# Performance work log

Hardware: AMD Instinct MI355X
Metric: run time of the kernel (lower is better)

Reference implementation:

```python
"""One inference step of a 2-layer hybrid recurrent decoder, run for a prompt group and a sample group that share the same weights.

Each layer (pre-norm, plain residual adds):
  h = RMSNorm(x);  z = h @ w_in   (one combined projection; its columns are split among all mixers and the merge gates)
  branch A: gated DeltaNet (width-4 causal conv + SiLU on q/k/v, L2-normed q/k, per-head decay, delta rule, gated RMSNorm)
  branch B: RWKV-7 time mixing (token shift, LoRA data-dependent decay, vector-valued generalised delta state update, group norm, bonus term, output gate)
  branch C: Griffin RG-LRU (width-4 causal conv, block-diagonal recurrence/input gates, a_t = sigmoid(L)^(8 r_t), GeLU gate branch)
  x = x + ( sum_b sigmoid(z_gate_b) * (y_b @ w_branch[b]) ) @ w_out
  x = x + relu(RMSNorm(x) @ w_up)^2 @ w_down
Final RMSNorm on the output of each group.

Inputs:
  x_prompt      (BATCH, SEQ, D_MODEL)          new sequences, positions 0..SEQ-1
  x_sample      (DEC_BATCH, DEC_SEQ, D_MODEL)  new tokens at positions PAST_LEN..PAST_LEN+DEC_SEQ-1
  state_a_S     (DEPTH, DEC_BATCH, A_HEADS, A_DK, A_DV)   gated-delta matrix state
  state_a_conv  (DEPTH, DEC_BATCH, A_CONV-1, A_CONV_CH)   last pre-conv q/k/v rows
  state_b_S     (DEPTH, DEC_BATCH, B_HEADS, B_N, B_N)     RWKV-7 state [value, key]
  state_b_shift (DEPTH, DEC_BATCH, 1, B_IN)               last pre-shift RWKV projection row
  state_c_h     (DEPTH, DEC_BATCH, C_WIDTH)               RG-LRU hidden vector
  state_c_conv  (DEPTH, DEC_BATCH, C_CONV-1, C_WIDTH)     last pre-conv RG-LRU input rows
  followed by the weights (leading DEPTH axis, except final_norm_g).

Returns the tuple
  (y_prompt (BATCH, SEQ, D_MODEL), y_sample (DEC_BATCH, DEC_SEQ, D_MODEL),
   p_a_S, p_a_conv, p_b_S, p_b_shift, p_c_h, p_c_conv,   prompt group states, layout as above with DEC_BATCH -> BATCH
   s_a_S, s_a_conv, s_b_S, s_b_shift, s_c_h, s_c_conv)   sample group updated states, layout as above
"""
import math
import jax
import jax.numpy as jnp
from jax import lax

D_MODEL = 1024
BATCH = 8
SEQ = 2048
DEPTH = 2
DEC_BATCH = 128
DEC_SEQ = 4

EPS = 1e-6
A_HEADS = D_MODEL // 256
A_DK = 128
A_DV = 128
A_QK_W = A_HEADS * A_DK
A_V_W = A_HEADS * A_DV
A_CONV = 4
A_CONV_CH = 2 * A_QK_W + A_V_W
A_CHUNK = 64
A_IN = A_CONV_CH + A_V_W + 2 * A_HEADS
B_N = 64
B_HEADS = D_MODEL // 128
B_W = B_HEADS * B_N
B_DECAY_LORA = 64
B_AAA_LORA = 64
B_GATE_LORA = 128
B_LN_EPS = 64e-5
B_IN = 3 * B_W + B_DECAY_LORA + B_AAA_LORA + B_GATE_LORA
C_WIDTH = D_MODEL // 2
C_BLOCKS = 8
C_BLOCK = C_WIDTH // C_BLOCKS
C_CONV = 4
C_POW = 8.0
C_IN = 2 * C_WIDTH
N_BRANCH = 3
BRANCH_W = A_V_W
G_IN = N_BRANCH * D_MODEL
N_IN = A_IN + B_IN + C_IN + G_IN
D_FF = 4 * D_MODEL


def split_cols(z, widths):
    out, off = [], 0
    for w in widths:
        out.append(z[..., off:off + w])
        off += w
    return out


def rmsnorm(x, g):
    xf = x.astype(jnp.float32)
    y = xf * lax.rsqrt(jnp.mean(xf * xf, axis=-1, keepdims=True) + EPS)
    return (y * g.astype(jnp.float32)).astype(x.dtype)


def l2norm(x):
    return x * lax.rsqrt(jnp.sum(x * x, axis=-1, keepdims=True) + EPS)


def causal_dwconv(x, buf, w):
    T = x.shape[1]
    width = w.shape[0]
    xp = jnp.concatenate([buf.astype(x.dtype), x], axis=1)
    y = xp[:, 0:T] * w[0]
    for j in range(1, width):
        y = y + xp[:, j:j + T] * w[j]
    return y, xp[:, T:]


def gated_delta_chunked(q, k, v, g, beta, S0):
    '''Chunked gated delta rule, exactly equal to the per-token recurrence
    S_t = exp(g_t) S_{t-1};  S_t += beta_t k_t (v_t - S_t^T k_t)^T;  o_t = S_t^T q_t.
    q,k (B,T,H,DK); v (B,T,H,DV); g, beta (B,T,H); S0 (B,H,DK,DV).'''
    Bsz, T, H, DK = q.shape
    DV = v.shape[-1]
    C = A_CHUNK
    n = -(-T // C)
    pad = n * C - T

    def padt(a):
        return jnp.pad(a, [(0, 0), (0, pad)] + [(0, 0)] * (a.ndim - 2))

    def to_chunks(a):
        a = a.reshape((Bsz, n, C) + a.shape[2:])
        return a.transpose((1, 0, 3, 2) + tuple(range(4, a.ndim)))

    q, k, v, g, beta = [to_chunks(padt(t)) for t in (q, k, v, g, beta)]
    gc = jnp.cumsum(g, axis=-1)
    idx = jnp.arange(C)
    causal = idx[:, None] >= idx[None, :]
    strict = idx[:, None] > idx[None, :]
    decay = jnp.exp(jnp.where(causal, gc[..., :, None] - gc[..., None, :], -jnp.inf))
    kb = k * beta[..., None]
    L = jnp.where(strict, jnp.einsum('nbhid,nbhjd->nbhij', kb, k) * decay, 0.0)
    A = jnp.eye(C, dtype=jnp.float32) + L
    rhs = jnp.concatenate([v * beta[..., None], kb * jnp.exp(gc)[..., None]], axis=-1)
    sol = lax.linalg.triangular_solve(A, rhs, left_side=True, lower=True, unit_diagonal=True)
    u, w = sol[..., :DV], sol[..., DV:]
    attn = jnp.einsum('nbhid,nbhjd->nbhij', q, k) * decay
    qg = q * jnp.exp(gc)[..., None]
    kdec = k * jnp.exp(gc[..., -1:] - gc)[..., None]
    glast = jnp.exp(gc[..., -1])

    def step(S, xs):
        u_c, w_c, attn_c, qg_c, kdec_c, gl_c = xs
        vnew = u_c - jnp.einsum('bhcd,bhde->bhce', w_c, S)
        o = jnp.einsum('bhcd,bhde->bhce', qg_c, S) + jnp.einsum('bhij,bhje->bhie', attn_c, vnew)
        S = S * gl_c[..., None, None] + jnp.einsum('bhcd,bhce->bhde', kdec_c, vnew)
        return S, o

    S, o = lax.scan(step, S0, (u, w, attn, qg, kdec, glast))
    o = o.transpose(1, 0, 3, 2, 4).reshape(Bsz, n * C, H, DV)[:, :T]
    return o, S


def gdn_branch(za, conv_buf, S0, p):
    Bsz, T, _ = za.shape
    f32 = jnp.float32
    qkv, z, b_raw, a_raw = split_cols(za, (A_CONV_CH, A_V_W, A_HEADS, A_HEADS))
    qkv, new_conv = causal_dwconv(qkv, conv_buf, p['a_conv_w'])
    qkv = jax.nn.silu(qkv.astype(f32))
    q, k, v = split_cols(qkv, (A_QK_W, A_QK_W, A_V_W))
    q = l2norm(q.reshape(Bsz, T, A_HEADS, A_DK)) * (A_DK ** -0.5)
    k = l2norm(k.reshape(Bsz, T, A_HEADS, A_DK))
    v = v.reshape(Bsz, T, A_HEADS, A_DV)
    beta = jax.nn.sigmoid(b_raw.astype(f32))
    g = -jnp.exp(p['a_A_log'].astype(f32)) * jax.nn.softplus(a_raw.astype(f32) + p['a_dt_bias'])
    o, S = gated_delta_chunked(q, k, v, g, beta, S0.astype(f32))
    o = o * lax.rsqrt(jnp.mean(o * o, axis=-1, keepdims=True) + EPS)
    o = o * p['a_norm_g'] * jax.nn.silu(z.astype(f32).reshape(Bsz, T, A_HEADS, A_DV))
    return o.reshape(Bsz, T, A_V_W), S, new_conv


def rwkv7_scan(r, w, k, v, kk, a, S0):
    def step(S, xs):
        r_t, w_t, k_t, v_t, kk_t, a_t = xs
        sa = jnp.einsum('bhvk,bhk->bhv', S, -kk_t)
        S = (S * w_t[:, :, None, :] + sa[..., None] * (kk_t * a_t)[:, :, None, :]
             + v_t[..., None] * k_t[:, :, None, :])
        o = jnp.einsum('bhvk,bhk->bhv', S, r_t)
        return S, o

    xs = tuple(jnp.moveaxis(t, 1, 0) for t in (r, w, k, v, kk, a))
    S, o = lax.scan(step, S0, xs)
    return jnp.moveaxis(o, 0, 1), S


def rwkv7_branch(zb, shift_buf, S0, p):
    Bsz, T, _ = zb.shape
    f32 = jnp.float32
    zb = zb.astype(f32)
    prev = jnp.concatenate([shift_buf.astype(f32), zb[:, :-1]], axis=1)
    zs = zb + (prev - zb) * p['b_mu']
    r, k, v, xw, xa, xg = split_cols(zs, (B_W, B_W, B_W, B_DECAY_LORA, B_AAA_LORA, B_GATE_LORA))
    w_log = -jax.nn.softplus(-(p['b_w0'] + jnp.tanh(xw) @ p['b_w_up'])) - 0.5
    decay = jnp.exp(-jnp.exp(w_log))
    a = jax.nn.sigmoid(p['b_a0'] + xa @ p['b_a_up'])
    g = jax.nn.sigmoid(xg) @ p['b_g_up']
    kk = k * p['b_k_k']
    k = k * (1.0 + (a - 1.0) * p['b_k_a'])
    r, k, v, kk, a, decay = [t.reshape(Bsz, T, B_HEADS, B_N) for t in (r, k, v, kk, a, decay)]
    kk = l2norm(kk)
    o, S = rwkv7_scan(r, decay, k, v, kk, a, S0.astype(f32))
    mu = jnp.mean(o, axis=-1, keepdims=True)
    var = jnp.mean(jnp.square(o - mu), axis=-1, keepdims=True)
    o = ((o - mu) * lax.rsqrt(var + B_LN_EPS)).reshape(Bsz, T, B_W) * p['b_ln_w'] + p['b_ln_b']
    bonus = jnp.sum(r * k * p['b_r_k'], axis=-1, keepdims=True) * v
    o = o + bonus.reshape(Bsz, T, B_W)
    return o * g, S, zb[:, -1:]


def diag_linear_scan(a, b, h0):
    b = b.at[:, 0].add(a[:, 0] * h0)

    def combine(lft, rgt):
        al, bl = lft
        ar, br = rgt
        return al * ar, ar * bl + br

    _, h = lax.associative_scan(combine, (a, b), axis=1)
    return h


def rglru_branch(zc, conv_buf, h0, p):
    Bsz, T, _ = zc.shape
    f32 = jnp.float32
    xb, gb = split_cols(zc, (C_WIDTH, C_WIDTH))
    xc, new_conv = causal_dwconv(xb, conv_buf, p['c_conv_w'])
    xc = (xc + p['c_conv_b']).astype(f32)
    xblk = xc.reshape(Bsz, T, C_BLOCKS, C_BLOCK)
    r = jax.nn.sigmoid(jnp.einsum('btgi,gij->btgj', xblk, p['c_wa']).reshape(Bsz, T, C_WIDTH) + p['c_ba'])
    i = jax.nn.sigmoid(jnp.einsum('btgi,gij->btgj', xblk, p['c_wx']).reshape(Bsz, T, C_WIDTH) + p['c_bx'])
    log_a = -C_POW * r * jax.nn.softplus(-p['c_L'].astype(f32))
    a = jnp.exp(log_a)
    b = jnp.sqrt(-jnp.expm1(2.0 * log_a)) * (i * xc)
    h = diag_linear_scan(a, b, h0.astype(f32))
    y = h * jax.nn.gelu(gb.astype(f32))
    return y, h[:, -1], new_conv


def hybrid_layer(x, a_S, a_conv, b_S, b_shift, c_h, c_conv, p):
    Bsz, T, _ = x.shape
    h = rmsnorm(x, p['norm1_g'])
    z = h @ p['w_in']
    za, zb, zc, zg = split_cols(z, (A_IN, B_IN, C_IN, G_IN))
    ya, a_S, a_conv = gdn_branch(za, a_conv, a_S, p)
    yb, b_S, b_shift = rwkv7_branch(zb, b_shift, b_S, p)
    yc, c_h, c_conv = rglru_branch(zc, c_conv, c_h, p)
    br = jnp.stack([ya, yb, yc], axis=2).astype(x.dtype)
    proj = jnp.einsum('btnc,ncd->btnd', br, p['w_branch'])
    gates = jax.nn.sigmoid(zg.reshape(Bsz, T, N_BRANCH, D_MODEL))
    x = x + (jnp.sum(gates * proj, axis=2) @ p['w_out']).astype(x.dtype)
    h2 = rmsnorm(x, p['norm2_g'])
    x = x + (jnp.square(jax.nn.relu(h2 @ p['w_up'])) @ p['w_down']).astype(x.dtype)
    return x, (a_S, a_conv, b_S, b_shift, c_h, c_conv)


def setup_inputs(seed: int = 0) -> dict:
    key = jax.random.key(seed)
    ks = iter(jax.random.split(key, 48))
    nrm = lambda shape, s: jax.random.normal(next(ks), shape, jnp.float32) * s
    uni = lambda shape, lo, hi: jax.random.uniform(next(ks), shape, jnp.float32, lo, hi)
    x_prompt = nrm((BATCH, SEQ, D_MODEL), 1.0)
    x_sample = nrm((DEC_BATCH, DEC_SEQ, D_MODEL), 1.0)
    state_a_S = nrm((DEPTH, DEC_BATCH, A_HEADS, A_DK, A_DV), 0.3)
    state_a_conv = nrm((DEPTH, DEC_BATCH, A_CONV - 1, A_CONV_CH), 1.0)
    state_b_S = nrm((DEPTH, DEC_BATCH, B_HEADS, B_N, B_N), 0.3)
    state_b_shift = nrm((DEPTH, DEC_BATCH, 1, B_IN), 1.0)
    state_c_h = nrm((DEPTH, DEC_BATCH, C_WIDTH), 0.5)
    state_c_conv = nrm((DEPTH, DEC_BATCH, C_CONV - 1, C_WIDTH), 1.0)
    norm1_g = 1.0 + nrm((DEPTH, D_MODEL), 0.01)
    w_in = nrm((DEPTH, D_MODEL, N_IN), D_MODEL ** -0.5)
    a_conv_w = nrm((DEPTH, A_CONV, A_CONV_CH), A_CONV ** -0.5)
    a_A_log = jnp.log(uni((DEPTH, A_HEADS), 1.0, 16.0))
    dt = jnp.exp(uni((DEPTH, A_HEADS), math.log(1e-3), math.log(1e-1)))
    a_dt_bias = dt + jnp.log(-jnp.expm1(-dt))
    a_norm_g = 1.0 + nrm((DEPTH, A_DV), 0.01)
    b_mu = uni((DEPTH, B_IN), 0.0, 1.0)
    b_w0 = uni((DEPTH, B_W), -6.0, -1.0)
    b_w_up = nrm((DEPTH, B_DECAY_LORA, B_W), 0.1 * B_DECAY_LORA ** -0.5)
    b_a0 = nrm((DEPTH, B_W), 0.1)
    b_a_up = nrm((DEPTH, B_AAA_LORA, B_W), 0.1 * B_AAA_LORA ** -0.5)
    b_g_up = nrm((DEPTH, B_GATE_LORA, B_W), B_GATE_LORA ** -0.5)
    b_k_k = 0.85 + nrm((DEPTH, B_W), 0.01)
    b_k_a = 1.0 + nrm((DEPTH, B_W), 0.01)
    b_r_k = nrm((DEPTH, B_HEADS, B_N), 0.1)
    b_ln_w = 1.0 + nrm((DEPTH, B_W), 0.01)
    b_ln_b = nrm((DEPTH, B_W), 0.01)
    c_conv_w = nrm((DEPTH, C_CONV, C_WIDTH), C_CONV ** -0.5)
    c_conv_b = nrm((DEPTH, C_WIDTH), 0.01)
    c_wa = nrm((DEPTH, C_BLOCKS, C_BLOCK, C_BLOCK), C_BLOCK ** -0.5)
    c_ba = nrm((DEPTH, C_WIDTH), 0.01)
    c_wx = nrm((DEPTH, C_BLOCKS, C_BLOCK, C_BLOCK), C_BLOCK ** -0.5)
    c_bx = nrm((DEPTH, C_WIDTH), 0.01)
    base = uni((DEPTH, C_WIDTH), 0.9, 0.999) ** (1.0 / C_POW)
    c_L = jnp.log(base) - jnp.log1p(-base)
    w_branch = nrm((DEPTH, N_BRANCH, BRANCH_W, D_MODEL), BRANCH_W ** -0.5)
    w_out = nrm((DEPTH, D_MODEL, D_MODEL), D_MODEL ** -0.5)
    norm2_g = 1.0 + nrm((DEPTH, D_MODEL), 0.01)
    w_up = nrm((DEPTH, D_MODEL, D_FF), D_MODEL ** -0.5)
    w_down = nrm((DEPTH, D_FF, D_MODEL), 0.5 * D_FF ** -0.5)
    final_norm_g = 1.0 + nrm((D_MODEL,), 0.01)
    return {'x_prompt': x_prompt, 'x_sample': x_sample,
            'state_a_S': state_a_S, 'state_a_conv': state_a_conv,
            'state_b_S': state_b_S, 'state_b_shift': state_b_shift,
            'state_c_h': state_c_h, 'state_c_conv': state_c_conv,
            'norm1_g': norm1_g, 'w_in': w_in,
            'a_conv_w': a_conv_w, 'a_A_log': a_A_log, 'a_dt_bias': a_dt_bias, 'a_norm_g': a_norm_g,
            'b_mu': b_mu, 'b_w0': b_w0, 'b_w_up': b_w_up, 'b_a0': b_a0, 'b_a_up': b_a_up,
            'b_g_up': b_g_up, 'b_k_k': b_k_k, 'b_k_a': b_k_a, 'b_r_k': b_r_k,
            'b_ln_w': b_ln_w, 'b_ln_b': b_ln_b,
            'c_conv_w': c_conv_w, 'c_conv_b': c_conv_b, 'c_wa': c_wa, 'c_ba': c_ba,
            'c_wx': c_wx, 'c_bx': c_bx, 'c_L': c_L,
            'w_branch': w_branch, 'w_out': w_out, 'norm2_g': norm2_g,
            'w_up': w_up, 'w_down': w_down, 'final_norm_g': final_norm_g}


def reference(x_prompt, x_sample, state_a_S, state_a_conv, state_b_S, state_b_shift, state_c_h, state_c_conv,
              norm1_g, w_in, a_conv_w, a_A_log, a_dt_bias, a_norm_g,
              b_mu, b_w0, b_w_up, b_a0, b_a_up, b_g_up, b_k_k, b_k_a, b_r_k, b_ln_w, b_ln_b,
              c_conv_w, c_conv_b, c_wa, c_ba, c_wx, c_bx, c_L,
              w_branch, w_out, norm2_g, w_up, w_down, final_norm_g):
    f32 = jnp.float32
    xp, xs = x_prompt, x_sample
    Bp = x_prompt.shape[0]
    p_new = [[] for _ in range(6)]
    s_new = [[] for _ in range(6)]
    for l in range(DEPTH):
        p = {'norm1_g': norm1_g[l], 'w_in': w_in[l],
             'a_conv_w': a_conv_w[l], 'a_A_log': a_A_log[l], 'a_dt_bias': a_dt_bias[l], 'a_norm_g': a_norm_g[l],
             'b_mu': b_mu[l], 'b_w0': b_w0[l], 'b_w_up': b_w_up[l], 'b_a0': b_a0[l], 'b_a_up': b_a_up[l],
             'b_g_up': b_g_up[l], 'b_k_k': b_k_k[l], 'b_k_a': b_k_a[l], 'b_r_k': b_r_k[l],
             'b_ln_w': b_ln_w[l], 'b_ln_b': b_ln_b[l],
             'c_conv_w': c_conv_w[l], 'c_conv_b': c_conv_b[l], 'c_wa': c_wa[l], 'c_ba': c_ba[l],
             'c_wx': c_wx[l], 'c_bx': c_bx[l], 'c_L': c_L[l],
             'w_branch': w_branch[l], 'w_out': w_out[l], 'norm2_g': norm2_g[l],
             'w_up': w_up[l], 'w_down': w_down[l]}
        xp, pst = hybrid_layer(
            xp,
            jnp.zeros((Bp, A_HEADS, A_DK, A_DV), f32),
            jnp.zeros((Bp, A_CONV - 1, A_CONV_CH), xp.dtype),
            jnp.zeros((Bp, B_HEADS, B_N, B_N), f32),
            jnp.zeros((Bp, 1, B_IN), xp.dtype),
            jnp.zeros((Bp, C_WIDTH), f32),
            jnp.zeros((Bp, C_CONV - 1, C_WIDTH), xp.dtype),
            p)
        xs, sst = hybrid_layer(xs, state_a_S[l], state_a_conv[l], state_b_S[l], state_b_shift[l],
                               state_c_h[l], state_c_conv[l], p)
        for j in range(6):
            p_new[j].append(pst[j])
            s_new[j].append(sst[j])
    y_prompt = rmsnorm(xp, final_norm_g)
    y_sample = rmsnorm(xs, final_norm_g)
    return (y_prompt, y_sample,
            jnp.stack(p_new[0]), jnp.stack(p_new[1]), jnp.stack(p_new[2]),
            jnp.stack(p_new[3]), jnp.stack(p_new[4]), jnp.stack(p_new[5]),
            jnp.stack(s_new[0]), jnp.stack(s_new[1]), jnp.stack(s_new[2]),
            jnp.stack(s_new[3]), jnp.stack(s_new[4]), jnp.stack(s_new[5]))
```

## Files before the change

### kernel.hip

```cpp
#include <hip/hip_runtime.h>
#include <cstdio>
#include <cstdint>
#include <cstddef>
#define GAS __attribute__((address_space(1)))
#define LAS __attribute__((address_space(3)))
#define CAS __attribute__((address_space(4)))
typedef unsigned short bf16;
typedef unsigned v4u __attribute__((ext_vector_type(4)));
typedef unsigned v2u __attribute__((ext_vector_type(2)));
typedef float f32x4 __attribute__((ext_vector_type(4)));
typedef float f32x2 __attribute__((ext_vector_type(2)));
typedef short bf16x8 __attribute__((ext_vector_type(8)));
typedef short bf16x4 __attribute__((ext_vector_type(4)));

constexpr int NWAVES = 8, NTHR = 512;
constexpr int D = 1024, DFF = 4096, MP = 16384, MS = 512, MROWS = MP + MS;
constexpr int SEQ = 2048, NB = 8, NSB = 128, TS = 4;
constexpr int NIN_SRC = 7944;
constexpr int NZ = 4864;
constexpr int ZA_Q = 0, ZA_K = 512, ZA_V = 1024, ZA_G = 1536, ZB_R = 2048, ZB_K = 2560, ZB_V = 3072, ZB_XW = 3584, ZB_XA = 3648, ZB_XG = 3712, ZC_X = 3840, ZC_G = 4352;
constexpr int NGATE = 3072, NWIN = NZ + NGATE;
constexpr float EPS = 1e-6f, B_LN_EPS = 64e-5f;

constexpr size_t MiB = 1u << 20;
constexpr size_t WS_CTL = 0, CTL_ZERO_BYTES = 1 * MiB;
constexpr size_t WS_WIN = 1 * MiB, WS_WBR = 17 * MiB, WS_WOUT = 20 * MiB, WS_WUP = 22 * MiB, WS_WDN = 30 * MiB, WS_MISCW = 38 * MiB;
constexpr size_t WS_XB = 39 * MiB, WS_SSQ = 72 * MiB, WS_BG = 74 * MiB, WS_HALO = 75 * MiB, WS_CSUM = 79 * MiB, WS_GL = 80 * MiB, WS_GW = 81 * MiB, WS_GATT = 97 * MiB;
constexpr size_t WS_M = 105 * MiB, WS_Z = 138 * MiB, WS_END = 295 * MiB;
static_assert(WS_Z + (size_t)MROWS * NZ * 2 <= WS_END && (size_t)MROWS * DFF * 2 <= (size_t)MROWS * NZ * 2, "ws map");
constexpr size_t MW_WSP = 0;
constexpr size_t MW_WCA = 64 * 1024;
constexpr size_t MW_WCX = 128 * 1024;
constexpr size_t HALO_A_OFF = 0;
constexpr size_t HALO_C_OFF = 3 * MiB;

constexpr int LDS_BYTES = 163840;
constexpr int MISC_OFF = LDS_BYTES - 256;

#define RLX_AGENT __ATOMIC_RELAXED, __HIP_MEMORY_SCOPE_AGENT
#define LDS_WAIT() asm volatile("s_waitcnt lgkmcnt(0)" ::: "memory")
#define VM_WAIT() asm volatile("s_waitcnt vmcnt(0)" ::: "memory")

typedef __bf16 bf16x2_t __attribute__((ext_vector_type(2)));
__device__ __forceinline__ unsigned pk2(float lo, float hi) { const f32x2 v = {lo, hi}; return __builtin_bit_cast(unsigned, __builtin_convertvector(v, bf16x2_t)); }
__device__ __forceinline__ unsigned f2bf(float f) { return pk2(f, 0.f) & 0xffffu; }
__device__ __forceinline__ float bf2f(unsigned short b) { return __builtin_bit_cast(float, ((unsigned)b) << 16); }
__device__ __forceinline__ float bflo(unsigned w) { return __builtin_bit_cast(float, w << 16); }
__device__ __forceinline__ float bfhi(unsigned w) { return __builtin_bit_cast(float, w & 0xffff0000u); }
__device__ __forceinline__ float fexp(float x) { return __expf(x); }
__device__ __forceinline__ float fsigmoid(float x) { return __builtin_amdgcn_rcpf(1.f + __expf(-x)); }
__device__ __forceinline__ float fsoftplus(float x) { return fmaxf(x, 0.f) + __logf(1.f + __expf(-fabsf(x))); }
__device__ __forceinline__ float fsilu(float x) { return x * fsigmoid(x); }
__device__ __forceinline__ float ftanh(float x) { const float e = __expf(2.f * x); return 1.f - 2.f * __builtin_amdgcn_rcpf(e + 1.f); }
__device__ __forceinline__ float fgelu(float x) { return 0.5f * x * (1.f + ftanh(0.7978845608028654f * (x + 0.044715f * x * x * x))); }
template <int CTRL> __device__ __forceinline__ float dppf(float x) { return __builtin_bit_cast(float, __builtin_amdgcn_mov_dpp(__builtin_bit_cast(int, x), CTRL, 0xf, 0xf, true)); }
__device__ __forceinline__ float sum8(float x) {
    x += dppf<0xB1>(x); x += dppf<0x4E>(x); x += dppf<0x141>(x); return x; }
__device__ __forceinline__ float sum16(float x) {
    x += dppf<0xB1>(x); x += dppf<0x4E>(x); x += dppf<0x141>(x); x += dppf<0x140>(x); return x; }
__device__ __forceinline__ float xor16f(float x) { return __builtin_bit_cast(float, __builtin_amdgcn_ds_swizzle(__builtin_bit_cast(int, x), 0x401F)); }
__device__ __forceinline__ float add_xor32(float x) {
    const auto r = __builtin_amdgcn_permlane32_swap(__builtin_bit_cast(unsigned, x), __builtin_bit_cast(unsigned, x), false, false);
    return __builtin_bit_cast(float, (unsigned)r[0]) + __builtin_bit_cast(float, (unsigned)r[1]); }
__device__ __forceinline__ float wave_sum(float v) { v = sum16(v); v += xor16f(v); return add_xor32(v); }
namespace pg8 {
#define PG8_LAS __attribute__((address_space(3)))
typedef unsigned short bf16_t;
constexpr int BM = 256, BK = 64, HALF = 128, HTB = HALF * BK * 2, STAGE_BYTES = 8 * HTB, NXCD = 8, WGM = 8;

__host__ __device__ __forceinline__ int lds_byte(int r, int c) { const int st = (r >> 4) * 2 + (c >> 5), rr = r & 15, cc = c & 31, ob = rr * 64 + cc * 2; return st * 1024 + (ob ^ (((ob >> 9) & 1) << 5)); }
__host__ __device__ __forceinline__ void stage_rc(int b, int& R, int& C) { const int st = b / 1024, sb = b % 1024, swz = sb ^ (((sb >> 9) & 1) << 5); R = (st >> 1) * 16 + swz / 64; C = (st & 1) * 32 + (swz % 64) / 2; }
__host__ __device__ __forceinline__ int perm32(int rho) { const int n = rho >> 4, i = rho & 15; return 8 * (i >> 2) + 4 * n + (i & 3); }

struct Unit { int pm, pn, aux; size_t a_off, b_off; };
struct Gemm { const bf16_t* A; int lda; const bf16_t* Bt; int K; };

struct Order {
    int nM, nN, nwg, G, c, rep;
    size_t a_tile, b_tile;
    __device__ __forceinline__ void init(int M, int N, int G_, int c_, int rep_, size_t a_tile_, size_t b_tile_) {
        nM = M / BM; nN = N / BM; nwg = nM * nN; G = G_; c = c_; rep = rep_; a_tile = a_tile_; b_tile = b_tile_;
        }
    __device__ __forceinline__ bool next(int i, Unit& u) const {
        int t = i, sub = i; if (rep == 3) { t = i / 3; sub = i - 3 * t; }
        const long L = (long)t * G + c; if (L >= nwg) return false;
        int wgid = (int)L; { const int q = nwg / NXCD, r = nwg % NXCD, xcd = wgid % NXCD, off = wgid / NXCD; wgid = (xcd < r ? xcd * (q + 1) : r * (q + 1) + (xcd - r) * q) + off; }
        const int nig = WGM * nN, gid = wgid / nig, fm = gid * WGM, gsz = (nM - fm) < WGM ? (nM - fm) : WGM;
        u.pm = fm + ((wgid % nig) % gsz); u.pn = (wgid % nig) / gsz; u.aux = sub;
        u.a_off = (size_t)u.pm * a_tile; u.b_off = (size_t)u.pn * b_tile;
        if (rep == 3) {
            u.a_off += (size_t)(3072 + 1024 * sub + (sub >> 1) * 3584); u.b_off += (size_t)sub * (1024 * 512 * 2); }
        return true;
    }
    __device__ __forceinline__ void a_ready(const Unit&) const {}
    __device__ __forceinline__ void done(const Unit&) const {}
};

__device__ __forceinline__ int gate_col(int t) { return t < 4 ? 256 * t : (t < 8 ? 2560 + 256 * (t - 4) : (t < 10 ? 1024 + 256 * (t - 8) : 3840 + 256 * (t - 10))); }
__device__ __forceinline__ unsigned cvt_pk_bf16(float lo, float hi) { const f32x2 v = {lo, hi}; return __builtin_bit_cast(unsigned, __builtin_convertvector(v, bf16x2_t)); }

__device__ __forceinline__ float row_rstd(const float* ssq, int row) {
    const f32x4* p = (const f32x4*)(ssq + (size_t)row * 16); const f32x4 a = p[0], b = p[1], c = p[2], d = p[3];
    const float s = ((a[0] + a[1]) + (a[2] + a[3])) + ((b[0] + b[1]) + (b[2] + b[3])) + ((c[0] + c[1]) + (c[2] + c[3])) + ((d[0] + d[1]) + (d[2] + d[3]));
    return __builtin_amdgcn_rsqf(s * (1.0f / 1024.0f) + 1e-6f);
}
template <int ACT> struct EpiRowScale {
    static constexpr bool PERM = true, AFTER_DRAIN = false, PREP = true;
    bf16_t* O; int ldc; const float* ssq;
    template <class Sched> __device__ __forceinline__ void prepare(PG8_LAS unsigned char* lds, const Sched& S, int tid) const {
        PG8_LAS float* tab = (PG8_LAS float*)(lds + STAGE_BYTES); Unit u;
        for (int i = 0; i < 8 && S.next(i, u); ++i) if (tid < 256) tab[i * 256 + tid] = row_rstd(ssq, u.pm * BM + tid);
        __syncthreads();
    }
    PG8_LAS unsigned char* ldsE;
    __device__ __forceinline__ void operator()(const f32x4 (&acc)[2][2][4][2], const Unit& u, int wr, int wc, int fr, int fq) const {
        const int row0 = u.pm * BM + wr * 64 + fr;
        int colt = u.pn * BM; if (ACT == 1) colt = gate_col(u.pn);
        const int col0 = colt + wc * 32 + 8 * fq;
#pragma unroll
        for (int ai = 0; ai < 2; ++ai)
#pragma unroll
            for (int m = 0; m < 4; ++m) { const int row = row0 + ai * HALF + m * 16; const float rs = ((const PG8_LAS float*)(ldsE + STAGE_BYTES))[u.aux * 256 + (row & 255)];
                bf16_t* rowp = O + (size_t)row * ldc + col0;
#pragma unroll
                for (int bj = 0; bj < 2; ++bj) { f32x4 v0 = acc[ai][bj][m][0] * rs, v1 = acc[ai][bj][m][1] * rs;
                    if (ACT == 1) {
#pragma unroll
                        for (int j = 0; j < 4; ++j) { v0[j] = __builtin_amdgcn_rcpf(1.f + __expf(-v0[j])); v1[j] = __builtin_amdgcn_rcpf(1.f + __expf(-v1[j])); } }
                    if (ACT == 2) {
#pragma unroll
                        for (int j = 0; j < 4; ++j) { const float a = fmaxf(v0[j], 0.f), b = fmaxf(v1[j], 0.f); v0[j] = a * a; v1[j] = b * b; } }
                    v4u w; w.x = cvt_pk_bf16(v0[0], v0[1]); w.y = cvt_pk_bf16(v0[2], v0[3]); w.z = cvt_pk_bf16(v1[0], v1[1]); w.w = cvt_pk_bf16(v1[2], v1[3]);
                    *(v4u*)(rowp + bj * HALF) = w; } }
    }
};
struct EpiBranch {
    static constexpr bool PERM = true, AFTER_DRAIN = false, PREP = false;
    bf16_t* Mb; const bf16_t* Zg; int ldz;
    __device__ __forceinline__ void operator()(const f32x4 (&acc)[2][2][4][2], const Unit& u, int wr, int wc, int fr, int fq) const {
        const int row0 = u.pm * BM + wr * 64 + fr; const int b = u.aux;
        const int col0 = u.pn * BM + wc * 32 + 8 * fq, g0 = gate_col(b * 4 + u.pn) + wc * 32 + 8 * fq;
#pragma unroll
        for (int ai = 0; ai < 2; ++ai)
#pragma unroll
            for (int m = 0; m < 4; ++m) { const int row = row0 + ai * HALF + m * 16;
                bf16_t* mp = Mb + (size_t)row * 1024 + col0; const bf16_t* gp = Zg + (size_t)row * ldz + g0;
                v4u gw2[2], ow2[2];
#pragma unroll
                for (int bj = 0; bj < 2; ++bj) { gw2[bj] = *(const v4u*)(gp + bj * HALF); if (b != 0) ow2[bj] = *(const v4u*)(mp + bj * HALF); }
#pragma unroll
                for (int bj = 0; bj < 2; ++bj) { const v4u gw = gw2[bj];
                    f32x4 v0 = acc[ai][bj][m][0], v1 = acc[ai][bj][m][1];
                    v0[0] *= bflo(gw.x); v0[1] *= bfhi(gw.x); v0[2] *= bflo(gw.y); v0[3] *= bfhi(gw.y);
                    v1[0] *= bflo(gw.z); v1[1] *= bfhi(gw.z); v1[2] *= bflo(gw.w); v1[3] *= bfhi(gw.w);
                    if (b != 0) { const v4u ow = ow2[bj];
                        v0[0] += bflo(ow.x); v0[1] += bfhi(ow.x); v0[2] += bflo(ow.y); v0[3] += bfhi(ow.y);
                        v1[0] += bflo(ow.z); v1[1] += bfhi(ow.z); v1[2] += bflo(ow.w); v1[3] += bfhi(ow.w); }
                    v4u w; w.x = cvt_pk_bf16(v0[0], v0[1]); w.y = cvt_pk_bf16(v0[2], v0[3]); w.z = cvt_pk_bf16(v1[0], v1[1]); w.w = cvt_pk_bf16(v1[2], v1[3]);
                    *(v4u*)(mp + bj * HALF) = w; }
                if (m & 1) asm volatile("" ::: "memory"); }
    }
};
struct EpiRes {
    static constexpr bool PERM = false, AFTER_DRAIN = false, PREP = false;
    const float* xp; const float* xs; float* out; bf16_t* xb; float* ssq;
    __device__ __forceinline__ void operator()(const f32x4 (&acc)[2][2][4][2], const Unit& u, int wr, int wc, int fr, int fq) const {
        const int row0 = u.pm * BM + wr * 64 + fr, col0 = u.pn * BM + wc * 32 + 4 * fq;
        const float* base = (u.pm < 64) ? xp + (size_t)row0 * 1024 : xs + (size_t)(row0 - 16384) * 1024;
#pragma unroll
        for (int ai = 0; ai < 2; ++ai)
#pragma unroll
            for (int m = 0; m < 4; ++m) { const size_t roff = (size_t)(ai * HALF + m * 16) * 1024 + col0; const int row = row0 + ai * HALF + m * 16;
                float ss = 0.f;
#pragma unroll
                for (int bj = 0; bj < 2; ++bj)
#pragma unroll
                    for (int n = 0; n < 2; ++n) { const f32x4 bs = *(const f32x4*)(base + roff + bj * HALF + n * 16); const f32x4 o = bs + acc[ai][bj][m][n];
                        *(f32x4*)(out + (size_t)row * 1024 + col0 + bj * HALF + n * 16) = o;
                        v2u w; w.x = cvt_pk_bf16(o[0], o[1]); w.y = cvt_pk_bf16(o[2], o[3]);
                        *(v2u*)(xb + (size_t)row * 1024 + col0 + bj * HALF + n * 16) = w;
                        ss += (o[0] * o[0] + o[1] * o[1]) + (o[2] * o[2] + o[3] * o[3]); }
                ss += xor16f(ss); ss = add_xor32(ss);
                if (fq == 0) ssq[(size_t)row * 16 + u.pn * 4 + wc] = ss;
                asm volatile("" ::: "memory"); }
    }
};

template <class Epi, class Sched, bool ALIGN_EPI = false, bool SP2 = false>
__device__ __forceinline__ void gemm_phase(PG8_LAS unsigned char* lds, const Gemm g, const Sched& S, const Epi& E) {
    int tid = threadIdx.x; asm volatile("" : "+v"(tid));
    const int wid = __builtin_amdgcn_readfirstlane(tid >> 6), lane = tid & 63, wr = wid >> 2, wc = wid & 3, fr = lane & 15, fq = lane >> 4;
    const int K = g.K, nt = K / BK, lda = g.lda;
    unsigned voffA[2], voffB[2];
#pragma unroll
    for (int i = 0; i < 2; ++i) { int R, C; stage_rc(tid * 16 + i * 8192, R, C); const int Rb = Epi::PERM ? ((R & ~31) + perm32(R & 31)) : R;
        voffA[i] = (unsigned)(R * lda + C) * 2u; voffB[i] = (unsigned)(Rb * K + C) * 2u; }
    const size_t kstep = (size_t)(BK * 2);
    const size_t hstepA = (size_t)HALF * lda * 2, hstepB = (size_t)HALF * K * 2;
    const unsigned ldsw = (unsigned)wid * 1024u;
    const int aoff = lds_byte(wr * 64 + fr, fq * 8), boff = lds_byte(wc * 32 + fr, fq * 8);
#define PG8_SA(b, h) (((b) * 2 + (h)) * HTB)
#define PG8_SB(b, h) ((4 + (b) * 2 + (h)) * HTB)
#define PG8_STAGE(bufoff, gbase, voff) do { _Pragma("unroll") for (int _i = 0; _i < 2; ++_i) \
        __builtin_amdgcn_global_load_lds((const unsigned*)((const char*)(gbase) + (voff)[_i]), (PG8_LAS unsigned*)(lds + (bufoff) + ldsw + _i * 8192), 16, 0, 0); } while (0)
#define PG8_LDA(dst, b, h) do { _Pragma("unroll") for (int m = 0; m < 4; ++m) _Pragma("unroll") for (int k = 0; k < 2; ++k) dst[m][k] = *(const PG8_LAS bf16x8*)(lds + PG8_SA(b, h) + aoff + m * 2048 + k * 1024); } while (0)
#define PG8_LDB(dst, b, h) do { _Pragma("unroll") for (int n = 0; n < 2; ++n) _Pragma("unroll") for (int k = 0; k < 2; ++k) dst[n][k] = *(const PG8_LAS bf16x8*)(lds + PG8_SB(b, h) + boff + n * 2048 + k * 1024); } while (0)
#define PG8_MMA(ai, bj, At, Bt) do { __builtin_amdgcn_s_setprio(1); _Pragma("unroll") for (int m = 0; m < 4; ++m) _Pragma("unroll") for (int n = 0; n < 2; ++n) _Pragma("unroll") for (int k = 0; k < 2; ++k) \
        acc[ai][bj][m][n] = __builtin_amdgcn_mfma_f32_16x16x32_bf16(Bt[n][k], At[m][k], acc[ai][bj][m][n], 0, 0, 0); __builtin_amdgcn_s_setprio(0); } while (0)
#define PG8_WAIT_V(n) asm volatile("s_waitcnt vmcnt(" #n ")" ::: "memory")
#define PG8_WAIT_L(n) asm volatile("s_waitcnt lgkmcnt(" #n ")" ::: "memory")
#define PG8_BAR __builtin_amdgcn_s_barrier()
#define PG8_SCHED __builtin_amdgcn_sched_barrier(0)
    if constexpr (Epi::PREP) E.prepare(lds, S, tid);
    Unit cur, nxt; int ui = 0;
    if (!S.next(0, cur)) return;
    f32x4 acc[2][2][4][2];
#pragma unroll
    for (int a = 0; a < 2; ++a)
#pragma unroll
        for (int b = 0; b < 2; ++b)
#pragma unroll
            for (int m = 0; m < 4; ++m)
#pragma unroll
                for (int n = 0; n < 2; ++n) acc[a][b][m][n] = (f32x4){0.f, 0.f, 0.f, 0.f};
    bf16x8 At[4][2], B0[2][2], B1[2][2];
    const char* cA = (const char*)g.A + cur.a_off; const char* cB = (const char*)g.Bt + cur.b_off;
    S.a_ready(cur);
    if constexpr (SP2) {
        PG8_STAGE(PG8_SB(0, 0), cB, voffB); PG8_STAGE(PG8_SB(0, 1), cB + hstepB, voffB); PG8_STAGE(PG8_SA(0, 0), cA, voffA); PG8_STAGE(PG8_SA(0, 1), cA + hstepA, voffA);
        if (wr == 1) PG8_BAR;
        PG8_WAIT_V(2); PG8_BAR;
        PG8_STAGE(PG8_SB(1, 0), cB + kstep, voffB); PG8_STAGE(PG8_SA(1, 0), cA + kstep, voffA); PG8_STAGE(PG8_SB(1, 1), cB + hstepB + kstep, voffB);
        PG8_WAIT_V(6); PG8_BAR;
    } else {
        PG8_STAGE(PG8_SB(0, 0), cB, voffB); PG8_STAGE(PG8_SA(0, 0), cA, voffA); PG8_STAGE(PG8_SB(0, 1), cB + hstepB, voffB); PG8_STAGE(PG8_SA(0, 1), cA + hstepA, voffA);
        if (wr == 1) PG8_BAR;
        PG8_WAIT_V(4); PG8_BAR;
        PG8_STAGE(PG8_SB(1, 0), cB + kstep, voffB); PG8_STAGE(PG8_SA(1, 0), cA + kstep, voffA); PG8_STAGE(PG8_SB(1, 1), cB + hstepB + kstep, voffB);
        PG8_WAIT_V(6); PG8_BAR;
    }
    for (;;) {
        const bool has_next = S.next(ui + 1, nxt);
        const char* nA = has_next ? (const char*)g.A + nxt.a_off : cA; const char* nB = has_next ? (const char*)g.Bt + nxt.b_off : cB;
        for (int t = 0; t < nt; t += 2) {
            const bool last = (t == nt - 2);
            const char* a1 = cA + (size_t)(t + 1) * kstep;
            const char* a2 = last ? nA : cA + (size_t)(t + 2) * kstep; const char* b2 = last ? nB : cB + (size_t)(t + 2) * kstep;
            const char* a3 = a2 + kstep; const char* b3 = b2 + kstep;
            if (last && has_next) S.a_ready(nxt);
            if constexpr (SP2) {
            PG8_LDB(B0, 0, 0); PG8_LDB(B1, 0, 1); PG8_SCHED; PG8_LDA(At, 0, 0); PG8_STAGE(PG8_SA(1, 1), a1 + hstepA, voffA);
            PG8_WAIT_V(8); PG8_WAIT_L(0); PG8_BAR; PG8_MMA(0, 0, At, B0); PG8_MMA(0, 1, At, B1); PG8_BAR; PG8_SCHED;
            PG8_LDA(At, 0, 1); PG8_STAGE(PG8_SB(0, 0), b2, voffB); PG8_STAGE(PG8_SB(0, 1), b2 + hstepB, voffB); PG8_STAGE(PG8_SA(0, 0), a2, voffA);
            PG8_WAIT_V(8); PG8_WAIT_L(0); PG8_BAR; PG8_MMA(1, 0, At, B0); PG8_MMA(1, 1, At, B1); PG8_BAR; PG8_SCHED;
            PG8_LDB(B0, 1, 0); PG8_LDB(B1, 1, 1); PG8_SCHED; PG8_LDA(At, 1, 0); PG8_STAGE(PG8_SA(0, 1), a2 + hstepA, voffA);
            PG8_WAIT_V(8); PG8_WAIT_L(0); PG8_BAR; PG8_MMA(0, 0, At, B0); PG8_MMA(0, 1, At, B1); PG8_BAR; PG8_SCHED;
            PG8_LDA(At, 1, 1); PG8_STAGE(PG8_SB(1, 0), b3, voffB); PG8_STAGE(PG8_SB(1, 1), b3 + hstepB, voffB); PG8_STAGE(PG8_SA(1, 0), a3, voffA);
            PG8_WAIT_V(8); PG8_WAIT_L(0); PG8_BAR; PG8_MMA(1, 0, At, B0); PG8_MMA(1, 1, At, B1); PG8_BAR; PG8_SCHED;
            } else {
            PG8_LDB(B0, 0, 0); PG8_SCHED; PG8_LDA(At, 0, 0); PG8_STAGE(PG8_SA(1, 1), a1 + hstepA, voffA);
            PG8_WAIT_L(8); PG8_BAR; PG8_WAIT_L(0); PG8_MMA(0, 0, At, B0); PG8_BAR; PG8_SCHED;
            PG8_LDB(B1, 0, 1); PG8_STAGE(PG8_SB(0, 0), b2, voffB);
            PG8_BAR; PG8_WAIT_L(0); PG8_MMA(0, 1, At, B1); PG8_BAR;
            PG8_LDA(At, 0, 1); PG8_STAGE(PG8_SA(0, 0), a2, voffA);
            PG8_BAR; PG8_WAIT_L(0); PG8_MMA(1, 0, At, B0); PG8_BAR; PG8_SCHED;
            PG8_STAGE(PG8_SB(0, 1), b2 + hstepB, voffB);
            PG8_WAIT_V(6); PG8_BAR; PG8_MMA(1, 1, At, B1); PG8_BAR;
            PG8_LDB(B0, 1, 0); PG8_SCHED; PG8_LDA(At, 1, 0); PG8_STAGE(PG8_SA(0, 1), a2 + hstepA, voffA);
            PG8_WAIT_L(8); PG8_BAR; PG8_WAIT_L(0); PG8_MMA(0, 0, At, B0); PG8_BAR; PG8_SCHED;
            PG8_LDB(B1, 1, 1); PG8_STAGE(PG8_SB(1, 0), b3, voffB);
            PG8_BAR; PG8_WAIT_L(0); PG8_MMA(0, 1, At, B1); PG8_BAR;
            PG8_LDA(At, 1, 1); PG8_STAGE(PG8_SA(1, 0), a3, voffA);
            PG8_BAR; PG8_WAIT_L(0); PG8_MMA(1, 0, At, B0); PG8_BAR; PG8_SCHED;
            PG8_STAGE(PG8_SB(1, 1), b3 + hstepB, voffB);
            PG8_WAIT_V(6); PG8_BAR; PG8_MMA(1, 1, At, B1); PG8_BAR;
            }
        }
        if constexpr (ALIGN_EPI) { if (wr == 0) PG8_BAR; }
        if constexpr (!Epi::AFTER_DRAIN) { E(acc, cur, wr, wc, fr, fq); S.done(cur); }
        if (!has_next) break;
#pragma unroll
        for (int a = 0; a < 2; ++a)
#pragma unroll
            for (int b = 0; b < 2; ++b)
#pragma unroll
                for (int m = 0; m < 4; ++m)
#pragma unroll
                    for (int n = 0; n < 2; ++n) acc[a][b][m][n] = (f32x4){0.f, 0.f, 0.f, 0.f};
        cur = nxt; cA = nA; cB = nB; ++ui;
        if constexpr (ALIGN_EPI) { if (wr == 1) PG8_BAR; }
    }
    PG8_WAIT_V(0);
    if constexpr (!ALIGN_EPI) { if (wr == 0) PG8_BAR; }
    PG8_BAR;
#undef PG8_SA
#undef PG8_SB
#undef PG8_STAGE
#undef PG8_LDA
#undef PG8_LDB
#undef PG8_MMA
#undef PG8_WAIT_V
#undef PG8_WAIT_L
#undef PG8_BAR
#undef PG8_SCHED
}
}
typedef GAS unsigned gu32;
#define XB_TMO      128
#define XB_XCNT(j)  (256  + 64 * (j))
#define XB_XSUB(j)  (1280 + 64 * (j))
#define XB_XGEN(j)  (2304 + 64 * (j))
#define XB_TOP      3328
#define XB_TOPGEN   3392
#define XCD_BAR_WORDS 3456
#define XB_SPIN_CAP (1u << 20)

__device__ __forceinline__ unsigned xb_ld(unsigned* p)              { return __hip_atomic_load(p, __ATOMIC_RELAXED, __HIP_MEMORY_SCOPE_AGENT); }
__device__ __forceinline__ unsigned xb_add(unsigned* p, unsigned v) { return __hip_atomic_fetch_add(p, v, __ATOMIC_RELAXED, __HIP_MEMORY_SCOPE_AGENT); }
__device__ __forceinline__ unsigned xb_xcc_id() { return (unsigned)__builtin_amdgcn_s_getreg((3 << 11) | 20) & 0xFu; }
#define XB_SPIN(cond, bar) do { unsigned _sp = 0; while (cond) { __builtin_amdgcn_s_sleep(1); \
    if ((++_sp & 255u) == 0u) { if (xb_ld(&(bar)[XB_TMO])) break; if (_sp > XB_SPIN_CAP) { atomicAdd(&(bar)[XB_TMO], 1u); break; } } } } while (0)

struct XcdBarrier {
    unsigned* bar; unsigned x; unsigned nparts;
    volatile LAS unsigned* st;
};
__device__ __forceinline__ XcdBarrier xcd_barrier_post(unsigned* bar, volatile LAS unsigned* st, unsigned nparts) {
    XcdBarrier b; b.bar = bar; b.x = xb_xcc_id(); b.st = st; b.nparts = nparts;
    if (threadIdx.x == 0) (void)xb_add(&bar[XB_XCNT(b.x)], 1u);
    return b;
}
__device__ __forceinline__ void xcd_barrier_complete(unsigned* bar, unsigned x, unsigned G, unsigned& nloc, unsigned& nx) {
    unsigned sum, cnt, mine, sp = 0u;
    for (;;) {
        sum = 0u; cnt = 0u; mine = 0u;
#pragma unroll
        for (unsigned j = 0; j < 16; ++j) { const unsigned c = xb_ld(&bar[XB_XCNT(j)]); sum += c; cnt += (c > 0u) ? 1u : 0u; mine = (j == x) ? c : mine; }
        if (sum == G) break;
        __builtin_amdgcn_s_sleep(1);
        if ((++sp & 255u) == 0u) { if (xb_ld(&bar[XB_TMO])) break; if (sp > XB_SPIN_CAP) { atomicAdd(&bar[XB_TMO], 1u); break; } }
    }
    nloc = mine > 0u ? mine : 1u; nx = cnt > 0u ? cnt : 1u;
}
__device__ __forceinline__ void xcd_barrier(const XcdBarrier& b0) {
    asm volatile("s_waitcnt vmcnt(0)" ::: "memory");
    __syncthreads();
    if (threadIdx.x == 0) {
        XcdBarrier b = b0; { unsigned* p = b.bar; unsigned x = b.x; asm volatile("" : "+s"(p), "+s"(x)); b.bar = p; b.x = x; }
        unsigned* bar = b.bar;
        __builtin_amdgcn_s_waitcnt(0);
        unsigned nloc = b.st[0], nx = b.st[1];
        if (nloc == 0u) { xcd_barrier_complete(bar, b.x, b.nparts, nloc, nx); b.st[0] = nloc; b.st[1] = nx; }
        const unsigned old = xb_add(&bar[XB_XSUB(b.x)], 1u);
        const unsigned gen = old / nloc;
        if (old + 1u == (gen + 1u) * nloc) {
            __builtin_amdgcn_fence(__ATOMIC_RELEASE, "agent");
            asm volatile("s_waitcnt vmcnt(0)" ::: "memory");
            const unsigned og = xb_add(&bar[XB_TOP], 1u);
            const unsigned tg = og / nx;
            if (og + 1u == (tg + 1u) * nx) xb_add(&bar[XB_TOPGEN], 1u);
            else XB_SPIN(xb_ld(&bar[XB_TOPGEN]) == tg, bar);
            __builtin_amdgcn_fence(__ATOMIC_ACQUIRE, "agent");
            xb_add(&bar[XB_XGEN(b.x)], 1u);
            asm volatile("s_waitcnt vmcnt(0)" ::: "memory");
        } else {
            XB_SPIN(xb_ld(&bar[XB_XGEN(b.x)]) == gen, bar);
            __builtin_amdgcn_fence(__ATOMIC_ACQUIRE, "agent");
            asm volatile("s_waitcnt vmcnt(0)" ::: "memory");
        }
    }
    __syncthreads();
}
constexpr size_t O_YX = 0, O_PAS = O_YX + (size_t)MROWS * D, O_PAC = O_PAS + (size_t)2 * NB * 4 * 128 * 128, O_PBS = O_PAC + (size_t)2 * NB * 3 * 1536, O_PBH = O_PBS + (size_t)2 * NB * 8 * 64 * 64,
                 O_PCH = O_PBH + (size_t)2 * NB * 1792, O_PCC = O_PCH + (size_t)2 * NB * 512, O_SAS = O_PCC + (size_t)2 * NB * 3 * 512, O_SAC = O_SAS + (size_t)2 * NSB * 4 * 128 * 128,
                 O_SBS = O_SAC + (size_t)2 * NSB * 3 * 1536, O_SBH = O_SBS + (size_t)2 * NSB * 8 * 64 * 64, O_SCH = O_SBH + (size_t)2 * NSB * 1792, O_SCC = O_SCH + (size_t)2 * NSB * 512;
struct Frame {
    LAS unsigned char* lds;
    int tid, lane, wave, G, bid;
    const float* const CAS* in;
    float* out;
    unsigned char* ws;
    int omask;
#define FPTR(name, T, expr) __device__ __forceinline__ T* name() const { return (T*)(expr); }
    FPTR(y_x, float, out + O_YX) FPTR(p_a_S, float, out + O_PAS) FPTR(p_a_conv, float, out + O_PAC) FPTR(p_b_S, float, out + O_PBS) FPTR(p_b_shift, float, out + O_PBH) FPTR(p_c_h, float, out + O_PCH) FPTR(p_c_conv, float, out + O_PCC)
    FPTR(s_a_S, float, out + O_SAS) FPTR(s_a_conv, float, out + O_SAC) FPTR(s_b_S, float, out + O_SBS) FPTR(s_b_shift, float, out + O_SBH) FPTR(s_c_h, float, out + O_SCH) FPTR(s_c_conv, float, out + O_SCC)
    FPTR(WIN, bf16, ws + WS_WIN) FPTR(WBR, bf16, ws + WS_WBR) FPTR(WOUT, bf16, ws + WS_WOUT) FPTR(WUP, bf16, ws + WS_WUP) FPTR(WDN, bf16, ws + WS_WDN)
    FPTR(WSP, float, ws + WS_MISCW + MW_WSP) FPTR(WCA, bf16, ws + WS_MISCW + MW_WCA) FPTR(WCX, bf16, ws + WS_MISCW + MW_WCX)
    FPTR(XB, bf16, ws + WS_XB) FPTR(SSQ, float, ws + WS_SSQ) FPTR(BG, float, ws + WS_BG) FPTR(HALO_A, bf16, ws + WS_HALO + HALO_A_OFF) FPTR(HALO_C, bf16, ws + WS_HALO + HALO_C_OFF)
    FPTR(CSUM, float, ws + WS_CSUM) FPTR(GL, float, ws + WS_GL) FPTR(GW, bf16, ws + WS_GW) FPTR(GATT, bf16, ws + WS_GATT) FPTR(Mb, bf16, ws + WS_M) FPTR(Z, bf16, ws + WS_Z)
#undef FPTR
};
__device__ __forceinline__ int opaque_tid(const Frame& F) { int t = F.tid; asm volatile("" : "+v"(t)); return t; }
constexpr int OM_A_S = 1, OM_A_CONV = 2, OM_B_S = 4, OM_B_SHIFT = 8, OM_C_H = 16, OM_C_CONV = 32, OM_Y = 64, OM_ALL = 127;

__device__ __forceinline__ void tr_item(const float* W, int ldw, int src_col0, int k0, const float* kscale, bf16* WT, int ldt, int dst_row0, LAS float* scr, int lane) {
    float v[32];
    const float* src = W + (size_t)(k0 + (lane >> 5)) * ldw + src_col0 + (lane & 31);
#pragma unroll
    for (int i = 0; i < 32; ++i) v[i] = src[(size_t)2 * i * ldw];
    if (kscale) {
#pragma unroll
        for (int i = 0; i < 32; ++i) v[i] *= kscale[k0 + 2 * i + (lane >> 5)]; }
#pragma unroll
    for (int i = 0; i < 32; ++i) scr[(2 * i + (lane >> 5)) * 33 + (lane & 31)] = v[i];
    LDS_WAIT(); asm volatile("" ::: "memory");
    const int c = lane & 7;
#pragma unroll
    for (int j = 0; j < 4; ++j) { const int n = (lane >> 3) + 8 * j; const LAS float* s = scr + (8 * c) * 33 + n;
        v4u o; o.x = pk2(s[0], s[33]); o.y = pk2(s[66], s[99]); o.z = pk2(s[132], s[165]); o.w = pk2(s[198], s[231]);
        *(GAS v4u*)(WT + (size_t)(dst_row0 + n) * ldt + k0 + 8 * c) = o; }
    LDS_WAIT(); asm volatile("" ::: "memory");
}
__device__ __forceinline__ void p0_weights(Frame& F, int l) {
    LAS float* scr = (LAS float*)(F.lds + F.wave * 16384);
    const int gw = F.bid * NWAVES + F.wave, NGW = F.G * NWAVES;
    const float* w_in = F.in[9] + (size_t)l * D * NIN_SRC; const float* g1 = F.in[8] + (size_t)l * D;
    const float* w_br = F.in[32] + (size_t)l * 3 * 512 * D; const float* w_out = F.in[33] + (size_t)l * D * D; const float* g2 = F.in[34] + (size_t)l * D;
    const float* w_up = F.in[35] + (size_t)l * D * DFF; const float* w_dn = F.in[36] + (size_t)l * DFF * D;
    const float* c_wa = F.in[27] + (size_t)l * 8 * 64 * 64; const float* c_wx = F.in[29] + (size_t)l * 8 * 64 * 64;
    constexpr int I_IN = 16 * 248, I_BR = 3 * 8 * 32, I_OUT = 16 * 32, I_UP = 16 * 128, I_DN = 64 * 32, I_C = 32;
    constexpr int NITEMS = I_IN + I_BR + I_OUT + I_UP + I_DN + I_C;
    for (int it = gw; it < NITEMS; it += NGW) {
        int r = it;
        if (r < I_IN) { const int kb = r / 248, nb = r % 248, n0 = nb * 32; tr_item(w_in, NIN_SRC, n0 + (n0 >= 2048 ? 8 : 0), kb * 64, g1, F.WIN(), D, n0, scr, F.lane); continue; } r -= I_IN;
        if (r < I_BR) { const int b = r / 256, q = r % 256, kb = q / 32, nb = q % 32; tr_item(w_br + (size_t)b * 512 * D, D, nb * 32, kb * 64, nullptr, F.WBR() + (size_t)b * D * 512, 512, nb * 32, scr, F.lane); continue; } r -= I_BR;
        if (r < I_OUT) { const int kb = r / 32, nb = r % 32; tr_item(w_out, D, nb * 32, kb * 64, nullptr, F.WOUT(), D, nb * 32, scr, F.lane); continue; } r -= I_OUT;
        if (r < I_UP) { const int kb = r / 128, nb = r % 128; tr_item(w_up, DFF, nb * 32, kb * 64, g2, F.WUP(), D, nb * 32, scr, F.lane); continue; } r -= I_UP;
        if (r < I_DN) { const int kb = r / 32, nb = r % 32; tr_item(w_dn, D, nb * 32, kb * 64, nullptr, F.WDN(), DFF, nb * 32, scr, F.lane); continue; } r -= I_DN;
        { const int which = r / 16, q = r % 16, g = q / 2, nb = q % 2; tr_item((which ? c_wx : c_wa) + (size_t)g * 4096, 64, nb * 32, 0, nullptr, (which ? F.WCX() : F.WCA()) + (size_t)g * 4096, 64, nb * 32, scr, F.lane); }
    }
    for (int i = F.bid * NTHR + F.tid; i < 8 * 1024; i += F.G * NTHR) { const int j = i >> 10, k = i & 1023; F.WSP()[i] = w_in[(size_t)k * NIN_SRC + 2048 + j] * g1[k]; }
}
__device__ __forceinline__ void p0_xb(Frame& F) {
    const int gw = F.bid * NWAVES + F.wave, NGW = F.G * NWAVES;
    for (int m = gw; m < MROWS; m += NGW) {
        const float* xr = (m < MP) ? F.in[0] + (size_t)m * D : F.in[1] + (size_t)(m - MP) * D;
        const f32x4* xp = (const f32x4*)xr + F.lane * 4; float s = 0.f; v4u o0, o1;
        const f32x4 a = xp[0], b = xp[1], c = xp[2], d = xp[3];
        s = (a[0] * a[0] + a[1] * a[1] + a[2] * a[2] + a[3] * a[3]) + (b[0] * b[0] + b[1] * b[1] + b[2] * b[2] + b[3] * b[3]) + (c[0] * c[0] + c[1] * c[1] + c[2] * c[2] + c[3] * c[3]) + (d[0] * d[0] + d[1] * d[1] + d[2] * d[2] + d[3] * d[3]);
        o0.x = pk2(a[0], a[1]); o0.y = pk2(a[2], a[3]); o0.z = pk2(b[0], b[1]); o0.w = pk2(b[2], b[3]);
        o1.x = pk2(c[0], c[1]); o1.y = pk2(c[2], c[3]); o1.z = pk2(d[0], d[1]); o1.w = pk2(d[2], d[3]);
        v4u* dst = (v4u*)(F.XB() + (size_t)m * D) + F.lane * 2; dst[0] = o0; dst[1] = o1;
        s = wave_sum(s);
        if (F.lane < 16) F.SSQ()[(size_t)m * 16 + F.lane] = (F.lane == 0) ? s : 0.f;
    }
}

__device__ __forceinline__ void p2_misc(Frame& F, int l) {
    const int gw = F.bid * NWAVES + F.wave, NGW = F.G * NWAVES, lane = F.lane;
    const float* A_log = F.in[11] + l * 4; const float* dtb = F.in[12] + l * 4;
    {   float wsp[8][16];
#pragma unroll
        for (int j = 0; j < 8; ++j)
#pragma unroll
            for (int e = 0; e < 16; ++e) wsp[j][e] = F.WSP()[j * 1024 + lane * 16 + e];
        for (int m = gw; m < MROWS; m += NGW) {
            const v4u* xp = (const v4u*)(F.XB() + (size_t)m * D) + lane * 2; const v4u x0 = xp[0], x1 = xp[1];
            float xv[16] = {bflo(x0.x), bfhi(x0.x), bflo(x0.y), bfhi(x0.y), bflo(x0.z), bfhi(x0.z), bflo(x0.w), bfhi(x0.w), bflo(x1.x), bfhi(x1.x), bflo(x1.y), bfhi(x1.y), bflo(x1.z), bfhi(x1.z), bflo(x1.w), bfhi(x1.w)};
            const float rs = pg8::row_rstd(F.SSQ(), m);
            float mine = 0.f;
#pragma unroll
            for (int j = 0; j < 8; ++j) { float s = 0.f;
#pragma unroll
                for (int e = 0; e < 16; ++e) s += xv[e] * wsp[j][e];
                s = wave_sum(s) * rs; if (lane == j) mine = s; }
            if (lane < 4) F.BG()[(size_t)m * 8 + lane] = fsigmoid(mine);
            else if (lane < 8) F.BG()[(size_t)m * 8 + lane] = -fexp(A_log[lane - 4]) * fsoftplus(mine + dtb[lane - 4]);
        }
    }
    for (int it = gw; it < NB * 32 * 3; it += NGW) { const int i = it % 3, c = (it / 3) % 32 + 1, b = it / 96; const size_t row = (size_t)b * SEQ + 64 * c - 3 + i;
        const bf16* zr = F.Z() + row * NZ; bf16* ha = F.HALO_A() + ((size_t)(b * 33 + c) * 3 + i) * 1536; bf16* hc = F.HALO_C() + ((size_t)(b * 33 + c) * 3 + i) * 512;
        for (int q = lane; q < 192; q += 64) ((v4u*)ha)[q] = ((const v4u*)zr)[q];
        ((v4u*)hc)[lane] = ((const v4u*)(zr + ZC_X))[lane];
        if (c == 32) {
            if (F.omask & OM_A_CONV) { float* o = F.p_a_conv() + ((size_t)(l * NB + b) * 3 + i) * 1536; for (int q = lane; q < 1536; q += 64) o[q] = bf2f(zr[q]); }
            if (F.omask & OM_C_CONV) { float* o = F.p_c_conv() + ((size_t)(l * NB + b) * 3 + i) * 512; for (int q = lane; q < 512; q += 64) o[q] = bf2f(zr[ZC_X + q]); }
        } }
    if (F.omask & OM_B_SHIFT) for (int b = gw; b < NB; b += NGW) { const bf16* zr = F.Z() + ((size_t)b * SEQ + SEQ - 1) * NZ + ZB_R; float* o = F.p_b_shift() + (size_t)(l * NB + b) * 1792; for (int q = lane; q < 1792; q += 64) o[q] = bf2f(zr[q]); }
    for (int it = gw; it < NSB * 3; it += NGW) { const int i = it % 3, sb = it / 3; const bf16* zr = F.Z() + ((size_t)MP + sb * TS + 1 + i) * NZ;
        if (F.omask & OM_A_CONV) { float* o = F.s_a_conv() + ((size_t)(l * NSB + sb) * 3 + i) * 1536; for (int q = lane; q < 1536; q += 64) o[q] = bf2f(zr[q]); }
        if (F.omask & OM_C_CONV) { float* o = F.s_c_conv() + ((size_t)(l * NSB + sb) * 3 + i) * 512; for (int q = lane; q < 512; q += 64) o[q] = bf2f(zr[ZC_X + q]); }
        if (i == 2 && (F.omask & OM_B_SHIFT)) { float* o = F.s_b_shift() + (size_t)(l * NSB + sb) * 1792; for (int q = lane; q < 1792; q += 64) o[q] = bf2f(zr[ZB_R + q]); } }
}

constexpr int RW_VEC = 0, RW_ABUF = 57344, RW_LOR = 74240, RW_KRAW = 98816, RW_OBUF = 107008, RW_PREV = 115200, RW_BON = 118784;
__device__ __forceinline__ void rwkv_unit(Frame& F, int l, int row0, int T, int h, const float* S0, const float* shift0, float* Sout) {
    const int tid = opaque_tid(F), lane = tid & 63, wv = __builtin_amdgcn_readfirstlane(tid >> 6);
    LAS float* vec = (LAS float*)(F.lds + RW_VEC); LAS bf16* abuf = (LAS bf16*)(F.lds + RW_ABUF); LAS float* lor = (LAS float*)(F.lds + RW_LOR);
    LAS float* kraw = (LAS float*)(F.lds + RW_KRAW); LAS float* obuf = (LAS float*)(F.lds + RW_OBUF); LAS float* prevb = (LAS float*)(F.lds + RW_PREV); LAS float* bon = (LAS float*)(F.lds + RW_BON);
    const float* mu = F.in[14] + (size_t)l * 1792; const float* w0 = F.in[15] + l * 512; const float* w_up = F.in[16] + (size_t)l * 64 * 512; const float* a0 = F.in[17] + l * 512;
    const float* a_up = F.in[18] + (size_t)l * 64 * 512; const float* g_up = F.in[19] + (size_t)l * 128 * 512; const float* k_k = F.in[20] + l * 512; const float* k_a = F.in[21] + l * 512;
    const float* r_k = F.in[22] + l * 512; const float* ln_w = F.in[23] + l * 512; const float* ln_b = F.in[24] + l * 512;
    const int mt = wv >> 2, nt = wv & 3, fq = lane >> 4, fr = lane & 15, hcB = h * 64 + nt * 16 + fr;
    bf16x8 Bw[2], Ba[2], Bg[4];
#pragma unroll
    for (int ks = 0; ks < 2; ++ks)
#pragma unroll
        for (int j = 0; j < 8; ++j) { const int k = 32 * ks + 8 * fq + j; Bw[ks][j] = (short)f2bf(w_up[(size_t)k * 512 + hcB]); Ba[ks][j] = (short)f2bf(a_up[(size_t)k * 512 + hcB]); }
#pragma unroll
    for (int ks = 0; ks < 4; ++ks)
#pragma unroll
        for (int j = 0; j < 8; ++j) { const int k = 32 * ks + 8 * fq + j; Bg[ks][j] = (short)f2bf(g_up[(size_t)k * 512 + hcB]); }
    const int sv = tid >> 3, sk0 = (tid & 7) * 8;
    float S[8];
#pragma unroll
    for (int j = 0; j < 8; ++j) S[j] = S0 ? S0[(size_t)sv * 64 + sk0 + j] : 0.f;
    for (int c = tid; c < 448; c += NTHR) { float p = 0.f;
        if (shift0) { const int zc = (c < 192) ? (ZB_R + (c >> 6) * 512 + h * 64 + (c & 63)) : (ZB_XW + (c - 192)); p = shift0[zc - ZB_R]; }
        prevb[c] = p; }
    __syncthreads();
    int pb = 0;
    for (int t0 = 0; t0 < T; t0 += 32) {
        const int CL = (T - t0) < 32 ? (T - t0) : 32;
        for (int qi = tid; qi < CL * 112; qi += NTHR) { const int i = qi / 112, c = (qi - i * 112) * 4;
            const int zc = (c < 192) ? (ZB_R + (c >> 6) * 512 + h * 64 + (c & 63)) : (ZB_XW + (c - 192));
            float cur[4] = {0.f, 0.f, 0.f, 0.f}, prv[4] = {0.f, 0.f, 0.f, 0.f};
            if (i < CL) { const v2u w = *(const v2u*)(F.Z() + (size_t)(row0 + t0 + i) * NZ + zc); cur[0] = bflo(w.x); cur[1] = bfhi(w.x); cur[2] = bflo(w.y); cur[3] = bfhi(w.y);
                if (i > 0) { const v2u p = *(const v2u*)(F.Z() + (size_t)(row0 + t0 + i - 1) * NZ + zc); prv[0] = bflo(p.x); prv[1] = bfhi(p.x); prv[2] = bflo(p.y); prv[3] = bfhi(p.y); }
                else { prv[0] = prevb[pb * 448 + c]; prv[1] = prevb[pb * 448 + c + 1]; prv[2] = prevb[pb * 448 + c + 2]; prv[3] = prevb[pb * 448 + c + 3]; }
                if (i == CL - 1) { prevb[(pb ^ 1) * 448 + c] = cur[0]; prevb[(pb ^ 1) * 448 + c + 1] = cur[1]; prevb[(pb ^ 1) * 448 + c + 2] = cur[2]; prevb[(pb ^ 1) * 448 + c + 3] = cur[3]; } }
            float zs[4];
#pragma unroll
            for (int j = 0; j < 4; ++j) zs[j] = cur[j] + (prv[j] - cur[j]) * mu[zc - ZB_R + j];
            if (c < 64) { LAS float* d = vec + (i * 7 + 4) * 64 + c; d[0] = zs[0]; d[1] = zs[1]; d[2] = zs[2]; d[3] = zs[3]; }
            else if (c < 128) { LAS float* d = kraw + i * 64 + (c - 64); d[0] = zs[0]; d[1] = zs[1]; d[2] = zs[2]; d[3] = zs[3]; }
            else if (c < 192) { LAS float* d = vec + (i * 7 + 5) * 64 + (c - 128); d[0] = zs[0]; d[1] = zs[1]; d[2] = zs[2]; d[3] = zs[3]; }
            else { const int cc = c - 192; float t4[4];
#pragma unroll
                for (int j = 0; j < 4; ++j) t4[j] = (cc < 64) ? ftanh(zs[j]) : ((cc < 128) ? zs[j] : fsigmoid(zs[j]));
                v2u w; w.x = pk2(t4[0], t4[1]); w.y = pk2(t4[2], t4[3]); *(LAS v2u*)(abuf + i * 264 + cc) = w; }
        }
        __syncthreads();
        {   f32x4 aw = {0.f, 0.f, 0.f, 0.f}, aa = aw, ag = aw;
            const LAS bf16* arow = abuf + (mt * 16 + fr) * 264 + 8 * fq;
#pragma unroll
            for (int ks = 0; ks < 2; ++ks) { const bf16x8 A1 = *(const LAS bf16x8*)(arow + 32 * ks), A2 = *(const LAS bf16x8*)(arow + 64 + 32 * ks);
                aw = __builtin_amdgcn_mfma_f32_16x16x32_bf16(A1, Bw[ks], aw, 0, 0, 0); aa = __builtin_amdgcn_mfma_f32_16x16x32_bf16(A2, Ba[ks], aa, 0, 0, 0); }
#pragma unroll
            for (int ks = 0; ks < 4; ++ks) { const bf16x8 A3 = *(const LAS bf16x8*)(arow + 128 + 32 * ks); ag = __builtin_amdgcn_mfma_f32_16x16x32_bf16(A3, Bg[ks], ag, 0, 0, 0); }
#pragma unroll
            for (int r = 0; r < 4; ++r) { const int tok = mt * 16 + 4 * fq + r, n = nt * 16 + fr; lor[(tok * 3 + 0) * 64 + n] = aw[r]; lor[(tok * 3 + 1) * 64 + n] = aa[r]; lor[(tok * 3 + 2) * 64 + n] = ag[r]; }
        }
        __syncthreads();
        {   const int i = tid >> 4, c0 = (tid & 15) * 4; float ss = 0.f, bs = 0.f; float kkv[4], av[4];
#pragma unroll
            for (int j = 0; j < 4; ++j) { const int c = c0 + j, hc = h * 64 + c;
                const float wl = lor[(i * 3 + 0) * 64 + c], al = lor[(i * 3 + 1) * 64 + c], gl = lor[(i * 3 + 2) * 64 + c];
                const float wlog = -fsoftplus(-(w0[hc] + wl)) - 0.5f; const float wdec = fexp(-fexp(wlog));
                const float a = fsigmoid(a0[hc] + al); const float kr = kraw[i * 64 + c]; const float kk = kr * k_k[hc];
                const float kp = kr * (1.f + (a - 1.f) * k_a[hc]);
                kkv[j] = kk; av[j] = a; ss += kk * kk; bs += vec[(i * 7 + 4) * 64 + c] * kp * r_k[hc];
                vec[(i * 7 + 1) * 64 + c] = wdec; vec[(i * 7 + 3) * 64 + c] = kp; vec[(i * 7 + 6) * 64 + c] = gl; }
            ss = sum16(ss); bs = sum16(bs); const float rn = __builtin_amdgcn_rsqf(ss + EPS);
#pragma unroll
            for (int j = 0; j < 4; ++j) { const int c = c0 + j; const float kn = kkv[j] * rn; vec[(i * 7 + 0) * 64 + c] = -kn; vec[(i * 7 + 2) * 64 + c] = kn * av[j]; }
            if ((tid & 15) == 0) bon[i] = bs;
        }
        __syncthreads();
        for (int t = 0; t < CL; ++t) {
            const LAS float* vp = vec + t * 7 * 64;
            const f32x4 n0 = *(const LAS f32x4*)(vp + 0 * 64 + sk0), n1 = *(const LAS f32x4*)(vp + 0 * 64 + sk0 + 4);
            const f32x4 w0v = *(const LAS f32x4*)(vp + 1 * 64 + sk0), w1v = *(const LAS f32x4*)(vp + 1 * 64 + sk0 + 4);
            const f32x4 a0v = *(const LAS f32x4*)(vp + 2 * 64 + sk0), a1v = *(const LAS f32x4*)(vp + 2 * 64 + sk0 + 4);
            const f32x4 k0v = *(const LAS f32x4*)(vp + 3 * 64 + sk0), k1v = *(const LAS f32x4*)(vp + 3 * 64 + sk0 + 4);
            const f32x4 r0v = *(const LAS f32x4*)(vp + 4 * 64 + sk0), r1v = *(const LAS f32x4*)(vp + 4 * 64 + sk0 + 4);
            const float vv = vp[5 * 64 + sv];
            float sa = (S[0] * n0[0] + S[1] * n0[1]) + (S[2] * n0[2] + S[3] * n0[3]) + (S[4] * n1[0] + S[5] * n1[1]) + (S[6] * n1[2] + S[7] * n1[3]);
            sa = sum8(sa);
            S[0] = S[0] * w0v[0] + sa * a0v[0] + vv * k0v[0]; S[1] = S[1] * w0v[1] + sa * a0v[1] + vv * k0v[1]; S[2] = S[2] * w0v[2] + sa * a0v[2] + vv * k0v[2]; S[3] = S[3] * w0v[3] + sa * a0v[3] + vv * k0v[3];
            S[4] = S[4] * w1v[0] + sa * a1v[0] + vv * k1v[0]; S[5] = S[5] * w1v[1] + sa * a1v[1] + vv * k1v[1]; S[6] = S[6] * w1v[2] + sa * a1v[2] + vv * k1v[2]; S[7] = S[7] * w1v[3] + sa * a1v[3] + vv * k1v[3];
            float oo = (S[0] * r0v[0] + S[1] * r0v[1]) + (S[2] * r0v[2] + S[3] * r0v[3]) + (S[4] * r1v[0] + S[5] * r1v[1]) + (S[6] * r1v[2] + S[7] * r1v[3]);
            oo = sum8(oo);
            if ((tid & 7) == 0) obuf[t * 64 + sv] = oo;
        }
        __syncthreads();
        {   const int i = tid >> 4, c0 = (tid & 15) * 4; float o4[4]; float s = 0.f;
#pragma unroll
            for (int j = 0; j < 4; ++j) { o4[j] = obuf[i * 64 + c0 + j]; s += o4[j]; }
            const float mean = sum16(s) * (1.f / 64.f); float q = 0.f;
#pragma unroll
            for (int j = 0; j < 4; ++j) { o4[j] -= mean; q += o4[j] * o4[j]; }
            const float rstd = __builtin_amdgcn_rsqf(sum16(q) * (1.f / 64.f) + B_LN_EPS); const float bo = bon[i];
            float y[4];
#pragma unroll
            for (int j = 0; j < 4; ++j) { const int c = c0 + j, hc = h * 64 + c; y[j] = (o4[j] * rstd * ln_w[hc] + ln_b[hc] + bo * vec[(i * 7 + 5) * 64 + c]) * vec[(i * 7 + 6) * 64 + c]; }
            if (i < CL) { v2u w; w.x = pk2(y[0], y[1]); w.y = pk2(y[2], y[3]); *(v2u*)(F.Z() + (size_t)(row0 + t0 + i) * NZ + ZB_R + h * 64 + c0) = w; }
        }
        __syncthreads();
        pb ^= 1;
    }
    if (F.omask & OM_B_S) {
#pragma unroll
        for (int j = 0; j < 8; ++j) Sout[(size_t)sv * 64 + sk0 + j] = S[j]; }
}

template <int I> struct SolveRows {
    static __device__ __forceinline__ void run(float (&X)[64], const LAS float* Lm, const LAS bf16* src, const LAS float* gcs, int cc, bool isk) {
        SolveRows<I - 1>::run(X, Lm, src, gcs, cc, isk);
        const float eg = gcs[128 + I]; float r = bf2f(src[I * 136 + cc]) * gcs[64 + I] * (isk ? eg : 1.0f);
#pragma unroll
        for (int j4 = 0; j4 < (I + 3) / 4; ++j4) { const f32x4 lv = *(const LAS f32x4*)(Lm + I * 64 + 4 * j4);
#pragma unroll
            for (int e = 0; e < 4; ++e) if (4 * j4 + e < I) r -= lv[e] * X[4 * j4 + e]; }
        X[I] = r; asm volatile("" ::: "memory"); }
};
template <> struct SolveRows<-1> { static __device__ __forceinline__ void run(float (&)[64], const LAS float*, const LAS bf16*, const LAS float*, int, bool) {} };
constexpr int AP_Q = 0, AP_K = 17408, AP_V = 34816, AP_L = 52224, AP_AT = 68608, AP_GC = 77824;
__device__ __forceinline__ void gdn_prep_unit(Frame& F, int l, int b, int c, int h) {
    const int tid = opaque_tid(F), lane = tid & 63, wv = __builtin_amdgcn_readfirstlane(tid >> 6);
    LAS bf16* qs = (LAS bf16*)(F.lds + AP_Q); LAS bf16* ks = (LAS bf16*)(F.lds + AP_K); LAS bf16* vs = (LAS bf16*)(F.lds + AP_V);
    LAS float* Lm = (LAS float*)(F.lds + AP_L); LAS bf16* at = (LAS bf16*)(F.lds + AP_AT); LAS float* gcs = (LAS float*)(F.lds + AP_GC);
    const float* conv_w = F.in[10] + (size_t)l * 4 * 1536;
    const size_t t0 = (size_t)b * SEQ + 64 * c; const int unit = (b * 32 + c) * 4 + h;
    {   const int tok = tid >> 3, cg = tid & 7;
#pragma unroll
        for (int seg = 0; seg < 3; ++seg) { const int col = seg * 512 + h * 128 + cg * 16; float acc[16];
#pragma unroll
            for (int e = 0; e < 16; ++e) acc[e] = 0.f;
#pragma unroll
            for (int tap = 0; tap < 4; ++tap) { const int j = tok + tap - 3; v4u x0 = {0u, 0u, 0u, 0u}, x1 = x0;
                if (j >= 0) { const v4u* p = (const v4u*)(F.Z() + (t0 + j) * NZ + col); x0 = p[0]; x1 = p[1]; }
                else if (c > 0) { const v4u* p = (const v4u*)(F.HALO_A() + ((size_t)(b * 33 + c) * 3 + (3 + j)) * 1536 + col); x0 = p[0]; x1 = p[1]; }
                const f32x4* wp = (const f32x4*)(conv_w + tap * 1536 + col); const f32x4 wa = wp[0], wb = wp[1], wc = wp[2], wd = wp[3];
                acc[0] += bflo(x0.x) * wa[0]; acc[1] += bfhi(x0.x) * wa[1]; acc[2] += bflo(x0.y) * wa[2]; acc[3] += bfhi(x0.y) * wa[3];
                acc[4] += bflo(x0.z) * wb[0]; acc[5] += bfhi(x0.z) * wb[1]; acc[6] += bflo(x0.w) * wb[2]; acc[7] += bfhi(x0.w) * wb[3];
                acc[8] += bflo(x1.x) * wc[0]; acc[9] += bfhi(x1.x) * wc[1]; acc[10] += bflo(x1.y) * wc[2]; acc[11] += bfhi(x1.y) * wc[3];
                acc[12] += bflo(x1.z) * wd[0]; acc[13] += bfhi(x1.z) * wd[1]; acc[14] += bflo(x1.w) * wd[2]; acc[15] += bfhi(x1.w) * wd[3]; }
            float ss = 0.f;
#pragma unroll
            for (int e = 0; e < 16; ++e) { acc[e] = fsilu(acc[e]); ss += acc[e] * acc[e]; }
            float sc = 1.f;
            if (seg < 2) { ss = sum8(ss); sc = __builtin_amdgcn_rsqf(ss + EPS); if (seg == 0) sc *= 0.08838834764831845f; }
            v4u o0, o1; o0.x = pk2(acc[0] * sc, acc[1] * sc); o0.y = pk2(acc[2] * sc, acc[3] * sc); o0.z = pk2(acc[4] * sc, acc[5] * sc); o0.w = pk2(acc[6] * sc, acc[7] * sc);
            o1.x = pk2(acc[8] * sc, acc[9] * sc); o1.y = pk2(acc[10] * sc, acc[11] * sc); o1.z = pk2(acc[12] * sc, acc[13] * sc); o1.w = pk2(acc[14] * sc, acc[15] * sc);
            LAS bf16* dst = (seg == 0 ? qs : (seg == 1 ? ks : vs)) + tok * 136 + cg * 16; *(LAS v4u*)dst = o0; *(LAS v4u*)(dst + 8) = o1; }
    }
    if (wv == 0) { const float g0 = F.BG()[(t0 + lane) * 8 + 4 + h]; const float be = F.BG()[(t0 + lane) * 8 + h];
        gcs[192 + lane] = g0; LDS_WAIT();
        float g = 0.f, glast = 0.f;
#pragma unroll 8
        for (int j = 0; j < 64; ++j) { const float v = gcs[192 + j]; glast += v; g += (j <= lane) ? v : 0.f; }
        LDS_WAIT();
        gcs[lane] = g; gcs[64 + lane] = be; gcs[128 + lane] = fexp(g); gcs[192 + lane] = fexp(glast - g);
        if (lane == 63) F.GL()[unit] = fexp(g); }
    __syncthreads();
    {   const int p = wv >> 2, mt = wv & 3, fq = lane >> 4, fr = lane & 15;
        const LAS bf16* Ar = (p == 0 ? ks : qs) + (mt * 16 + fr) * 136 + 8 * fq;
#pragma unroll
        for (int nt = 0; nt < 4; ++nt) { f32x4 acc = {0.f, 0.f, 0.f, 0.f};
            if (nt <= mt) { const LAS bf16* Br = ks + (nt * 16 + fr) * 136 + 8 * fq;
#pragma unroll
                for (int kst = 0; kst < 4; ++kst) acc = __builtin_amdgcn_mfma_f32_16x16x32_bf16(*(const LAS bf16x8*)(Ar + 32 * kst), *(const LAS bf16x8*)(Br + 32 * kst), acc, 0, 0, 0); }
#pragma unroll
            for (int r = 0; r < 4; ++r) { const int i = mt * 16 + 4 * fq + r, j = nt * 16 + fr; const float dec = fexp(fminf(gcs[i] - gcs[j], 0.f));
                if (p == 0) Lm[i * 64 + j] = (i > j) ? gcs[64 + i] * acc[r] * dec : 0.f;
                else at[i * 72 + j] = (bf16)f2bf((i >= j) ? acc[r] * dec : 0.f); } }
    }
    __syncthreads();
    if (tid < 256) {
        float X[64]; const int cc = tid & 127;
        SolveRows<63>::run(X, Lm, (tid < 128) ? vs : ks, gcs, cc, tid >= 128);
        if (tid < 128) {
#pragma unroll
            for (int i = 0; i < 64; ++i) F.Z()[(t0 + i) * NZ + ZA_V + h * 128 + cc] = (bf16)f2bf(X[i]); }
        else {
#pragma unroll
            for (int i = 0; i < 64; ++i) F.GW()[(size_t)unit * 8192 + i * 128 + cc] = (bf16)f2bf(X[i]); }
    } else {
        const int t2 = tid - 256;
        for (int ch = t2; ch < 1024; ch += 256) { const int i = ch >> 4, d0 = (ch & 15) * 8; const v4u q = *(const LAS v4u*)(qs + i * 136 + d0); const float e = gcs[128 + i];
            v4u o; o.x = pk2(bflo(q.x) * e, bfhi(q.x) * e); o.y = pk2(bflo(q.y) * e, bfhi(q.y) * e); o.z = pk2(bflo(q.z) * e, bfhi(q.z) * e); o.w = pk2(bflo(q.w) * e, bfhi(q.w) * e);
            *(v4u*)(F.Z() + (t0 + i) * NZ + ZA_Q + h * 128 + d0) = o; }
        for (int ch = t2; ch < 1024; ch += 256) { const int kd = ch >> 3, tg = ch & 7; float v[8];
#pragma unroll
            for (int j = 0; j < 8; ++j) v[j] = bf2f(ks[(8 * tg + j) * 136 + kd]) * gcs[192 + 8 * tg + j];
            v4u o; o.x = pk2(v[0], v[1]); o.y = pk2(v[2], v[3]); o.z = pk2(v[4], v[5]); o.w = pk2(v[6], v[7]);
            *(v4u*)(F.Z() + (t0 + (kd >> 1)) * NZ + ZA_K + h * 128 + (kd & 1) * 64 + 8 * tg) = o; }
        for (int ch = t2; ch < 512; ch += 256) { const int i = ch >> 3, j0 = (ch & 7) * 8; *(v4u*)(F.GATT() + (size_t)unit * 4096 + i * 64 + j0) = *(const LAS v4u*)(at + i * 72 + j0); }
    }
    __syncthreads();
}

constexpr int AS_W = 0, AS_QG = 17408, AS_U = 34816, AS_KT = 52224, AS_AT = 70656, AS_G = 79872, AS_PS = 97280, AS_RS = 99328;
__device__ __forceinline__ bf16x8 frag_perm(const LAS bf16* rowp) {
    const bf16x4 lo = *(const LAS bf16x4*)rowp, hi = *(const LAS bf16x4*)(rowp + 16);
    return (bf16x8){lo[0], lo[1], lo[2], lo[3], hi[0], hi[1], hi[2], hi[3]};
}
__device__ __forceinline__ bf16x8 pack_acc(const f32x4 a, const f32x4 b) {
    const unsigned w0 = pg8::cvt_pk_bf16(a[0], a[1]), w1 = pg8::cvt_pk_bf16(a[2], a[3]), w2 = pg8::cvt_pk_bf16(b[0], b[1]), w3 = pg8::cvt_pk_bf16(b[2], b[3]);
    const v4u w = {w0, w1, w2, w3}; return __builtin_bit_cast(bf16x8, w);
}
__device__ __forceinline__ void gdn_scan_unit(Frame& F, int l, int b, int h) {
    const int tid = opaque_tid(F), lane = tid & 63, e = __builtin_amdgcn_readfirstlane(tid >> 6), fq = lane >> 4, fr = lane & 15, dv = 16 * e + fr;
    LAS bf16* wS = (LAS bf16*)(F.lds + AS_W); LAS bf16* qgS = (LAS bf16*)(F.lds + AS_QG); LAS bf16* uS = (LAS bf16*)(F.lds + AS_U);
    LAS bf16* ktS = (LAS bf16*)(F.lds + AS_KT); LAS bf16* atS = (LAS bf16*)(F.lds + AS_AT); LAS bf16* gS = (LAS bf16*)(F.lds + AS_G);
    LAS float* ps = (LAS float*)(F.lds + AS_PS); LAS float* rsv = (LAS float*)(F.lds + AS_RS);
    const float ng = (F.in[13] + l * 128)[dv];
    f32x4 S[8];
#pragma unroll
    for (int t = 0; t < 8; ++t) S[t] = (f32x4){0.f, 0.f, 0.f, 0.f};
    v4u pw[2], pq[2], pu[2], pk[2], pg[2], pa; float pgl;
    const int i0 = tid >> 4, d0 = (tid & 15) * 8;
#define AS_FETCH(c) do { const size_t _t0 = (size_t)b * SEQ + 64 * (c); const int _un = (b * 32 + (c)) * 4 + h; \
        _Pragma("unroll") for (int _j = 0; _j < 2; ++_j) { const int _i = i0 + 32 * _j; const bf16* _zr = F.Z() + (_t0 + _i) * NZ + h * 128 + d0; \
            pw[_j] = *(const v4u*)(F.GW() + (size_t)_un * 8192 + _i * 128 + d0); pq[_j] = *(const v4u*)(_zr + ZA_Q); pu[_j] = *(const v4u*)(_zr + ZA_V); pk[_j] = *(const v4u*)(_zr + ZA_K); pg[_j] = *(const v4u*)(_zr + ZA_G); } \
        pa = *(const v4u*)(F.GATT() + (size_t)_un * 4096 + (tid >> 3) * 64 + (tid & 7) * 8); pgl = F.GL()[_un]; } while (0)
    AS_FETCH(0);
    float yprev[4][4];
    for (int c = 0; c < 32; ++c) {
        const size_t t0 = (size_t)b * SEQ + 64 * c;
#pragma unroll
        for (int j = 0; j < 2; ++j) { const int i = i0 + 32 * j;
            *(LAS v4u*)(wS + i * 136 + d0) = pw[j]; *(LAS v4u*)(qgS + i * 136 + d0) = pq[j]; *(LAS v4u*)(uS + i * 136 + d0) = pu[j]; *(LAS v4u*)(gS + i * 136 + d0) = pg[j];
            { const int part = tid & 15; *(LAS v4u*)(ktS + (2 * i + (part >> 3)) * 72 + (part & 7) * 8) = pk[j]; } }
        *(LAS v4u*)(atS + (tid >> 3) * 72 + (tid & 7) * 8) = pa;
        const float glast = pgl;
        __syncthreads();
        if (c > 0) {
#pragma unroll
            for (int mt = 0; mt < 4; ++mt)
#pragma unroll
                for (int r = 0; r < 4; ++r) F.Z()[(t0 - 64 + 16 * mt + 4 * fq + r) * NZ + ZA_G + h * 128 + dv] = (bf16)f2bf(yprev[mt][r]); }
        if (c + 1 < 32) AS_FETCH(c + 1);
        bf16x8 Sb[4];
#pragma unroll
        for (int kt = 0; kt < 4; ++kt) Sb[kt] = pack_acc(S[2 * kt], S[2 * kt + 1]);
        f32x4 vn[4], oo[4];
#pragma unroll
        for (int mt = 0; mt < 4; ++mt) { f32x4 pw_ = {0.f, 0.f, 0.f, 0.f}, po = pw_;
            bf16x8 fw[4], fqg[4];
#pragma unroll
            for (int kt = 0; kt < 4; ++kt) { fw[kt] = frag_perm(wS + (16 * mt + fr) * 136 + 32 * kt + 4 * fq); fqg[kt] = frag_perm(qgS + (16 * mt + fr) * 136 + 32 * kt + 4 * fq); }
            float u4[4];
#pragma unroll
            for (int r = 0; r < 4; ++r) u4[r] = bf2f(uS[(16 * mt + 4 * fq + r) * 136 + dv]);
#pragma unroll
            for (int kt = 0; kt < 4; ++kt) { pw_ = __builtin_amdgcn_mfma_f32_16x16x32_bf16(fw[kt], Sb[kt], pw_, 0, 0, 0); po = __builtin_amdgcn_mfma_f32_16x16x32_bf16(fqg[kt], Sb[kt], po, 0, 0, 0); }
#pragma unroll
            for (int r = 0; r < 4; ++r) vn[mt][r] = u4[r] - pw_[r];
            oo[mt] = po; }
        bf16x8 Vb[2];
        Vb[0] = pack_acc(vn[0], vn[1]); Vb[1] = pack_acc(vn[2], vn[3]);
        {   bf16x8 fat[4][2];
#pragma unroll
            for (int mt = 0; mt < 4; ++mt)
#pragma unroll
                for (int k2 = 0; k2 < 2; ++k2) fat[mt][k2] = frag_perm(atS + (16 * mt + fr) * 72 + 32 * k2 + 4 * fq);
#pragma unroll
            for (int mt = 0; mt < 4; ++mt)
#pragma unroll
                for (int k2 = 0; k2 < 2; ++k2) oo[mt] = __builtin_amdgcn_mfma_f32_16x16x32_bf16(fat[mt][k2], Vb[k2], oo[mt], 0, 0, 0); }
#pragma unroll
        for (int th = 0; th < 2; ++th) { bf16x8 fkt[4][2];
#pragma unroll
            for (int t = 0; t < 4; ++t)
#pragma unroll
                for (int k2 = 0; k2 < 2; ++k2) fkt[t][k2] = frag_perm(ktS + (16 * (4 * th + t) + fr) * 72 + 32 * k2 + 4 * fq);
#pragma unroll
            for (int t = 0; t < 4; ++t) { f32x4 a = S[4 * th + t] * glast;
#pragma unroll
                for (int k2 = 0; k2 < 2; ++k2) a = __builtin_amdgcn_mfma_f32_16x16x32_bf16(fkt[t][k2], Vb[k2], a, 0, 0, 0);
                S[4 * th + t] = a; } }
        float gate[4][4];
#pragma unroll
        for (int mt = 0; mt < 4; ++mt)
#pragma unroll
            for (int r = 0; r < 4; ++r) { gate[mt][r] = bf2f(gS[(16 * mt + 4 * fq + r) * 136 + dv]); const float q = sum16(oo[mt][r] * oo[mt][r]); if (fr == 0) ps[e * 64 + 16 * mt + 4 * fq + r] = q; }
        __syncthreads();
        if (tid < 64) { float s = 0.f;
#pragma unroll
            for (int w = 0; w < 8; ++w) s += ps[w * 64 + tid];
            rsv[tid] = __builtin_amdgcn_rsqf(s * (1.f / 128.f) + EPS); }
        __syncthreads();
#pragma unroll
        for (int mt = 0; mt < 4; ++mt)
#pragma unroll
            for (int r = 0; r < 4; ++r) { const int tok = 16 * mt + 4 * fq + r; yprev[mt][r] = oo[mt][r] * rsv[tok] * ng * fsilu(gate[mt][r]); }
        __syncthreads();
    }
    {   const size_t t0 = (size_t)b * SEQ + 64 * 32;
#pragma unroll
        for (int mt = 0; mt < 4; ++mt)
#pragma unroll
            for (int r = 0; r < 4; ++r) F.Z()[(t0 - 64 + 16 * mt + 4 * fq + r) * NZ + ZA_G + h * 128 + dv] = (bf16)f2bf(yprev[mt][r]); }
#undef AS_FETCH
    if (F.omask & OM_A_S) { float* o = F.p_a_S() + ((size_t)(l * NB + b) * 4 + h) * 128 * 128;
#pragma unroll
        for (int t = 0; t < 8; ++t)
#pragma unroll
            for (int r = 0; r < 4; ++r) o[(size_t)(16 * t + 4 * fq + r) * 128 + dv] = S[t][r]; }
}

constexpr int GS_QKV = 0, GS_PART = 2048, GS_PART2 = 4096, GS_RED = 6144;
__device__ __forceinline__ void gdn_sample_unit(Frame& F, int l, int sb, int h) {
    const int tid = opaque_tid(F), lane = tid & 63, wv = __builtin_amdgcn_readfirstlane(tid >> 6), dv = tid & 127, kg = tid >> 7;
    LAS float* qkv = (LAS float*)(F.lds + GS_QKV); LAS float* part = (LAS float*)(F.lds + GS_PART); LAS float* part2 = (LAS float*)(F.lds + GS_PART2); LAS float* red = (LAS float*)(F.lds + GS_RED);
    const float* conv_w = F.in[10] + (size_t)l * 4 * 1536; const float* cst = F.in[3] + ((size_t)l * NSB + sb) * 3 * 1536;
    const float* S0 = F.in[2] + (((size_t)l * NSB + sb) * 4 + h) * 128 * 128; const float ng = (F.in[13] + l * 128)[dv];
    float S[32];
#pragma unroll
    for (int j = 0; j < 32; ++j) S[j] = S0[(size_t)(32 * kg + j) * 128 + dv];
    for (int t = 0; t < TS; ++t) {
        const size_t row = (size_t)MP + sb * TS + t;
        if (tid < 384) { const int seg = tid >> 7, col = seg * 512 + h * 128 + dv; float y = 0.f;
#pragma unroll
            for (int tap = 0; tap < 4; ++tap) { const int j = t + tap - 3; const float x = (j >= 0) ? bf2f(F.Z()[((size_t)MP + sb * TS + j) * NZ + col]) : cst[(size_t)(j + 3) * 1536 + col]; y += x * conv_w[tap * 1536 + col]; }
            y = fsilu(y); qkv[seg * 128 + dv] = y;
            if (seg < 2) { const float ss = wave_sum(y * y); if (lane == 0) red[wv] = ss; } }
        __syncthreads();
        const float rnq = __builtin_amdgcn_rsqf(red[0] + red[1] + EPS) * 0.08838834764831845f, rnk = __builtin_amdgcn_rsqf(red[2] + red[3] + EPS);
        const float beta = F.BG()[row * 8 + h], eg = fexp(F.BG()[row * 8 + 4 + h]);
        float pd = 0.f;
#pragma unroll
        for (int j = 0; j < 32; ++j) { S[j] *= eg; pd += S[j] * qkv[128 + 32 * kg + j]; }
        part[kg * 128 + dv] = pd * rnk;
        __syncthreads();
        const float tot = (part[dv] + part[128 + dv]) + (part[256 + dv] + part[384 + dv]);
        const float dd = beta * (qkv[256 + dv] - tot) * rnk; float po = 0.f;
#pragma unroll
        for (int j = 0; j < 32; ++j) { S[j] += qkv[128 + 32 * kg + j] * dd; po += S[j] * qkv[32 * kg + j]; }
        part2[kg * 128 + dv] = po * rnq;
        __syncthreads();
        float o = 0.f;
        if (kg == 0) { o = (part2[dv] + part2[128 + dv]) + (part2[256 + dv] + part2[384 + dv]); const float ss = wave_sum(o * o); if (lane == 0) red[4 + wv] = ss; }
        __syncthreads();
        if (kg == 0) { const float rs = __builtin_amdgcn_rsqf((red[4] + red[5]) * (1.f / 128.f) + EPS); bf16* gp = F.Z() + row * NZ + ZA_G + h * 128 + dv;
            *gp = (bf16)f2bf(o * rs * ng * fsilu(bf2f(*gp))); }
        __syncthreads();
    }
    if (F.omask & OM_A_S) { float* o = F.s_a_S() + (((size_t)l * NSB + sb) * 4 + h) * 128 * 128;
#pragma unroll
        for (int j = 0; j < 32; ++j) o[(size_t)(32 * kg + j) * 128 + dv] = S[j]; }
}

constexpr int CP_XA = 0, CP_RI = 66560;
template <bool SAMPLE>
__device__ __forceinline__ void rglru_prep_unit(Frame& F, int l, int b, int c) {
    const int tid = opaque_tid(F), lane = tid & 63, g = __builtin_amdgcn_readfirstlane(tid >> 6), fq = lane >> 4, fr = lane & 15, ch = tid;
    LAS bf16* xa = (LAS bf16*)(F.lds + CP_XA); LAS float* ri = (LAS float*)(F.lds + CP_RI);
    const float* cw = F.in[25] + (size_t)l * 4 * 512; const float cb = (F.in[26] + l * 512)[ch];
    const float* ba = F.in[28] + l * 512; const float* bx = F.in[30] + l * 512; const float cL = (F.in[31] + l * 512)[ch];
    const size_t t0 = SAMPLE ? (size_t)MP + 64 * b : (size_t)b * SEQ + 64 * c;
    const float w0 = cw[ch], w1 = cw[512 + ch], w2 = cw[1024 + ch], w3 = cw[1536 + ch];
    {   float xm3 = 0.f, xm2 = 0.f, xm1 = 0.f;
        if (!SAMPLE && c > 0) { const bf16* hp = F.HALO_C() + (size_t)(b * 33 + c) * 3 * 512 + ch; xm3 = bf2f(hp[0]); xm2 = bf2f(hp[512]); xm1 = bf2f(hp[1024]); }
#pragma unroll 1
        for (int tb = 0; tb < 64; tb += 16) { float xr[16];
#pragma unroll
            for (int t = 0; t < 16; ++t) xr[t] = bf2f(F.Z()[(t0 + tb + t) * NZ + ZC_X + ch]);
#pragma unroll
            for (int t = 0; t < 16; ++t) {
                if (SAMPLE && (t & 3) == 0) { const float* sp = F.in[7] + ((size_t)l * NSB + 16 * b + ((tb + t) >> 2)) * 3 * 512 + ch; xm3 = sp[0]; xm2 = sp[512]; xm1 = sp[1024]; }
                const float x = xr[t];
                const float v = w0 * xm3 + w1 * xm2 + w2 * xm1 + w3 * x + cb; xm3 = xm2; xm2 = xm1; xm1 = x;
                xa[(tb + t) * 520 + ch] = (bf16)f2bf(v); } } }
    bf16x8 Ba[4][2], Bx[4][2];
#pragma unroll
    for (int nt = 0; nt < 4; ++nt)
#pragma unroll
        for (int ks = 0; ks < 2; ++ks) { Ba[nt][ks] = *(const bf16x8*)(F.WCA() + (size_t)g * 4096 + (16 * nt + fr) * 64 + 32 * ks + 8 * fq); Bx[nt][ks] = *(const bf16x8*)(F.WCX() + (size_t)g * 4096 + (16 * nt + fr) * 64 + 32 * ks + 8 * fq); }
    const float sp = fsoftplus(-cL);
    float P = 1.f, hl = 0.f;
    __syncthreads();
#pragma unroll
    for (int mt = 0; mt < 4; ++mt) {
        {   f32x4 ar[4], ai[4];
#pragma unroll
            for (int nt = 0; nt < 4; ++nt) { ar[nt] = (f32x4){0.f, 0.f, 0.f, 0.f}; ai[nt] = ar[nt]; }
#pragma unroll
            for (int ks = 0; ks < 2; ++ks) { const bf16x8 A = *(const LAS bf16x8*)(xa + (16 * mt + fr) * 520 + g * 64 + 32 * ks + 8 * fq);
#pragma unroll
                for (int nt = 0; nt < 4; ++nt) { ar[nt] = __builtin_amdgcn_mfma_f32_16x16x32_bf16(A, Ba[nt][ks], ar[nt], 0, 0, 0); ai[nt] = __builtin_amdgcn_mfma_f32_16x16x32_bf16(A, Bx[nt][ks], ai[nt], 0, 0, 0); } }
#pragma unroll
            for (int nt = 0; nt < 4; ++nt) { const int co = g * 64 + 16 * nt + fr; const float bav = ba[co], bxv = bx[co];
#pragma unroll
                for (int r = 0; r < 4; ++r) { const int tl = 4 * fq + r; *(LAS f32x2*)(ri + (tl * 512 + co) * 2) = (f32x2){fsigmoid(ar[nt][r] + bav), fsigmoid(ai[nt][r] + bxv)}; } }
        }
        __syncthreads();
        float gbv[16];
#pragma unroll
        for (int tl = 0; tl < 16; ++tl) gbv[tl] = bf2f(F.Z()[(t0 + 16 * mt + tl) * NZ + ZC_G + ch]);
#pragma unroll
        for (int tl = 0; tl < 16; ++tl) { const int t = 16 * mt + tl; const f32x2 rv = *(const LAS f32x2*)(ri + (tl * 512 + ch) * 2);
            const float log_a = -8.f * rv[0] * sp; const float a = fexp(log_a); const float bb = sqrtf(fmaxf(-expm1f(2.f * log_a), 0.f)) * (rv[1] * bf2f(xa[t * 520 + ch]));
            bf16* gp = F.Z() + (t0 + t) * NZ + ZC_G + ch; const float ge = fgelu(gbv[tl]);
            if (SAMPLE) {
                if ((t & 3) == 0) hl = (F.in[6] + ((size_t)l * NSB + 16 * b + (t >> 2)) * 512)[ch];
                hl = a * hl + bb; *gp = (bf16)f2bf(hl * ge);
                if ((t & 3) == 3 && (F.omask & OM_C_H)) (F.s_c_h() + ((size_t)l * NSB + 16 * b + (t >> 2)) * 512)[ch] = hl;
            } else { P *= a; hl = a * hl + bb; F.Z()[(t0 + t) * NZ + ZC_X + ch] = (bf16)f2bf(P * ge); *gp = (bf16)f2bf(hl * ge); } }
        __syncthreads();
    }
    if (!SAMPLE) { float* cs = F.CSUM() + ((size_t)(b * 32 + c) * 512 + ch) * 2; cs[0] = P; cs[1] = hl; }
}
__device__ __forceinline__ void rglru_fix_unit(Frame& F, int l, int b, int c) {
    const int ch = opaque_tid(F); float carry = 0.f;
    {   f32x2 cs[31];
#pragma unroll
        for (int j = 0; j < 31; ++j) cs[j] = (j < c) ? *(const f32x2*)(F.CSUM() + ((size_t)(b * 32 + j) * 512 + ch) * 2) : (f32x2){1.f, 0.f};
#pragma unroll
        for (int j = 0; j < 31; ++j) carry = cs[j][0] * carry + cs[j][1]; }
    const size_t t0 = (size_t)b * SEQ + 64 * c;
#pragma unroll 1
    for (int tb = 0; tb < 64; tb += 16) { float a1[16], a2[16];
#pragma unroll
        for (int t = 0; t < 16; ++t) { const bf16* p = F.Z() + (t0 + tb + t) * NZ; a1[t] = bf2f(p[ZC_X + ch]); a2[t] = bf2f(p[ZC_G + ch]); }
#pragma unroll
        for (int t = 0; t < 16; ++t) F.Z()[(t0 + tb + t) * NZ + ZC_G + ch] = (bf16)f2bf(a1[t] * carry + a2[t]); }
    if (c == 31 && (F.omask & OM_C_H)) { const float* cs = F.CSUM() + ((size_t)(b * 32 + 31) * 512 + ch) * 2; (F.p_c_h() + (size_t)(l * NB + b) * 512)[ch] = cs[0] * carry + cs[1]; }
}
typedef short bf16x4s __attribute__((ext_vector_type(4)));
__device__ __forceinline__ f32x4 mfma16(bf16x4s a, bf16x4s b, f32x4 c) { return __builtin_amdgcn_mfma_f32_16x16x16bf16_1k(a, b, c, 0, 0, 0); }
__device__ __forceinline__ bf16x4s cvt4(const f32x4 a) { const v2u w = {pg8::cvt_pk_bf16(a[0], a[1]), pg8::cvt_pk_bf16(a[2], a[3])}; return __builtin_bit_cast(bf16x4s, w); }
constexpr int RC_ABUF = 0, RC_RF = 16896, RC_KRAW = 25088, RC_VF = 33280, RC_LOR = 41472, RC_LW = 66048, RC_PV = 74240, RC_PG = 82432, RC_PR = 90624, RC_PK = 98816,
              RC_AH = 107008, RC_BH = 111616, RC_KH = 116224, RC_RH = 120832, RC_AHT = 125440, RC_BTT = 129536, RC_KTT = 133632, RC_VT = 137728, RC_GC = 141824, RC_RN = 142336, RC_OB = 142464, RC_PREV = 150656, RC_MU = 154240;
__device__ __forceinline__ f32x4 add_eye(f32x4 x, int fq, int fr) {
#pragma unroll
    for (int r = 0; r < 4; ++r) x[r] += (4 * fq + r == fr) ? 1.f : 0.f;
    return x; }
__device__ __forceinline__ void rwkv_chain_chunked(Frame& F, int l, int b, int h) {
    const int tid = opaque_tid(F), lane0 = tid & 63, wv = __builtin_amdgcn_readfirstlane(tid >> 6);
#define RC_LANE() int lane = lane0; asm volatile("" : "+v"(lane)); const int fq = lane >> 4, fr = lane & 15; (void)fq; (void)fr
    const int hc = h * 64 + lane0;
    LAS unsigned char* L = F.lds;
    LAS bf16* abuf = (LAS bf16*)(L + RC_ABUF); LAS float* rf = (LAS float*)(L + RC_RF); LAS float* kraw = (LAS float*)(L + RC_KRAW); LAS float* vf = (LAS float*)(L + RC_VF);
    LAS float* lor = (LAS float*)(L + RC_LOR); LAS float* LW = (LAS float*)(L + RC_LW); LAS float* PV = (LAS float*)(L + RC_PV); LAS float* PG = (LAS float*)(L + RC_PG);
    LAS float* PR = (LAS float*)(L + RC_PR); LAS float* PK = (LAS float*)(L + RC_PK); LAS float* RN = (LAS float*)(L + RC_RN);
    LAS bf16* AH = (LAS bf16*)(L + RC_AH); LAS bf16* BH = (LAS bf16*)(L + RC_BH); LAS bf16* KH = (LAS bf16*)(L + RC_KH); LAS bf16* RH = (LAS bf16*)(L + RC_RH);
    LAS bf16* AHT = (LAS bf16*)(L + RC_AHT); LAS bf16* BTT = (LAS bf16*)(L + RC_BTT); LAS bf16* KTT = (LAS bf16*)(L + RC_KTT); LAS bf16* VT = (LAS bf16*)(L + RC_VT); LAS float* GC = (LAS float*)(L + RC_GC);
    LAS float* OB = (LAS float*)(L + RC_OB); LAS float* prevb = (LAS float*)(L + RC_PREV); LAS float* muL = (LAS float*)(L + RC_MU);
    const float* mu = F.in[14] + (size_t)l * 1792; const float* w_up = F.in[16] + (size_t)l * 64 * 512; const float* a_up = F.in[18] + (size_t)l * 64 * 512; const float* g_up = F.in[19] + (size_t)l * 128 * 512;
    const float w0c = (F.in[15] + l * 512)[hc], a0c = (F.in[17] + l * 512)[hc], kkc = (F.in[20] + l * 512)[hc], kac = (F.in[21] + l * 512)[hc];
    const float* k_k = F.in[20] + l * 512; const float* r_k = F.in[22] + l * 512; const float* ln_w = F.in[23] + l * 512; const float* ln_b = F.in[24] + l * 512;
    const size_t row0 = (size_t)b * SEQ;
    const int nt = wv & 3, half = wv >> 2;
    bf16x8 Bq[4];
    { RC_LANE(); const int hcB = h * 64 + nt * 16 + fr;
    if (half == 0) {
#pragma unroll
        for (int ks = 0; ks < 2; ++ks)
#pragma unroll
            for (int j = 0; j < 8; ++j) { const int k = 32 * ks + 8 * fq + j; Bq[ks][j] = (short)f2bf(w_up[(size_t)k * 512 + hcB]); Bq[2 + ks][j] = (short)f2bf(a_up[(size_t)k * 512 + hcB]); }
    } else {
#pragma unroll
        for (int ks = 0; ks < 4; ++ks)
#pragma unroll
            for (int j = 0; j < 8; ++j) { const int k = 32 * ks + 8 * fq + j; Bq[ks][j] = (short)f2bf(g_up[(size_t)k * 512 + hcB]); }
    } }
    f32x4 ST[4];
#pragma unroll
    for (int kt = 0; kt < 4; ++kt) ST[kt] = (f32x4){0.f, 0.f, 0.f, 0.f};
    for (int c = tid; c < 896; c += NTHR) prevb[c] = 0.f;
    const int t2 = tid - 256, e1i = (t2 >> 4) & 15, lq = t2 & 15;
    v2u cq[14], pq[14]; f32x4 kk4r = {0.f, 0.f, 0.f, 0.f};
#define RC_ZCOLJ(j) (((j) < 3) ? (ZB_R + (j) * 512 + h * 64 + 4 * lq) : (ZB_XW + ((j) - 3) * 64 + 4 * lq))
#define RC_PREFETCH(t0) do { if (wv >= 4) { _Pragma("unroll") for (int s2 = 0; s2 < 2; ++s2) _Pragma("unroll") for (int j = 0; j < 7; ++j) { const int zc = RC_ZCOLJ(j), i = 16 * s2 + e1i; \
        cq[7 * s2 + j] = *(const v2u*)(F.Z() + (row0 + (t0) + i) * NZ + zc); pq[7 * s2 + j] = *(const v2u*)(F.Z() + (row0 + (t0) + (i > 0 ? i - 1 : 0)) * NZ + zc); } } } while (0)
#define RC_E1(pb) do { if (wv >= 4) { _Pragma("unroll") for (int s2 = 0; s2 < 2; ++s2) _Pragma("unroll") for (int j = 0; j < 7; ++j) { const int cc = 64 * j + 4 * lq, i = 16 * s2 + e1i; \
        const v2u cw = cq[7 * s2 + j], pw2 = pq[7 * s2 + j]; \
        float cur[4] = {bflo(cw.x), bfhi(cw.x), bflo(cw.y), bfhi(cw.y)}, prv[4] = {bflo(pw2.x), bfhi(pw2.x), bflo(pw2.y), bfhi(pw2.y)}; \
        if (s2 == 0) { const f32x4 pl = *(const LAS f32x4*)(prevb + (pb) * 448 + cc); if (e1i == 0) { prv[0] = pl[0]; prv[1] = pl[1]; prv[2] = pl[2]; prv[3] = pl[3]; } } \
        if (s2 == 1) { if (e1i == 15) *(LAS f32x4*)(prevb + ((pb) ^ 1) * 448 + cc) = (f32x4){cur[0], cur[1], cur[2], cur[3]}; } \
        const f32x4 m4 = *(const LAS f32x4*)(muL + cc); float zs[4]; _Pragma("unroll") for (int e = 0; e < 4; ++e) zs[e] = cur[e] + (prv[e] - cur[e]) * m4[e]; \
        if (j < 3) { LAS float* d = (j == 0 ? rf : (j == 1 ? kraw : vf)) + i * 64 + 4 * lq; *(LAS f32x4*)d = (f32x4){zs[0], zs[1], zs[2], zs[3]}; \
            if (j == 1) { const f32x4 kk4 = kk4r; float ss = (zs[0] * kk4[0]) * (zs[0] * kk4[0]) + (zs[1] * kk4[1]) * (zs[1] * kk4[1]) + (zs[2] * kk4[2]) * (zs[2] * kk4[2]) + (zs[3] * kk4[3]) * (zs[3] * kk4[3]); \
                ss = sum16(ss); if (lq == 0) RN[i] = __builtin_amdgcn_rsqf(ss + EPS); } } \
        else { float t4[4]; _Pragma("unroll") for (int e = 0; e < 4; ++e) t4[e] = (j == 3) ? ftanh(zs[e]) : ((j == 4) ? zs[e] : fsigmoid(zs[e])); \
            v2u w; w.x = pk2(t4[0], t4[1]); w.y = pk2(t4[2], t4[3]); *(LAS v2u*)(abuf + i * 264 + (j - 3) * 64 + 4 * lq) = w; } } } } while (0)
    const int pc0 = (tid & 15) * 4;
    const f32x4 p_rk = *(const f32x4*)(r_k + h * 64 + pc0), p_lw = *(const f32x4*)(ln_w + h * 64 + pc0), p_lb = *(const f32x4*)(ln_b + h * 64 + pc0);
#define RC_POST(tp) do { int tq = tid; asm volatile("" : "+v"(tq)); const int t = tq >> 4, c0 = (tq & 15) * 4; \
        f32x4 o4 = *(const LAS f32x4*)(OB + t * 64 + c0); const f32x4 r4 = *(const LAS f32x4*)(PR + t * 64 + c0), k4 = *(const LAS f32x4*)(PK + t * 64 + c0), v4 = *(const LAS f32x4*)(PV + t * 64 + c0), g4 = *(const LAS f32x4*)(PG + t * 64 + c0); \
        const float bs = sum16((r4[0] * k4[0] * p_rk[0] + r4[1] * k4[1] * p_rk[1]) + (r4[2] * k4[2] * p_rk[2] + r4[3] * k4[3] * p_rk[3])); \
        const float mean = sum16((o4[0] + o4[1]) + (o4[2] + o4[3])) * (1.f / 64.f); o4 = o4 - mean; \
        const float rstd = __builtin_amdgcn_rsqf(sum16((o4[0] * o4[0] + o4[1] * o4[1]) + (o4[2] * o4[2] + o4[3] * o4[3])) * (1.f / 64.f) + B_LN_EPS); \
        const f32x4 y = (o4 * rstd * p_lw + p_lb + v4 * bs) * g4; \
        v2u w; w.x = pk2(y[0], y[1]); w.y = pk2(y[2], y[3]); *(v2u*)(F.Z() + (row0 + (tp) + t) * NZ + ZB_R + h * 64 + c0) = w; } while (0)
    for (int c = tid; c < 448; c += NTHR) muL[c] = mu[((c < 192) ? ((c >> 6) * 512 + h * 64 + (c & 63)) : (1536 + (c - 192)))];
    if (wv >= 4) kk4r = *(const f32x4*)(k_k + h * 64 + 4 * lq);
    __syncthreads();
    RC_PREFETCH(0);
    RC_E1(0);
    __syncthreads();
    int pb = 1;
    for (int t0 = 0; t0 < SEQ; t0 += 32) {
        if (t0 > 0) RC_POST(t0 - 32);
        if (t0 + 32 < SEQ) RC_PREFETCH(t0 + 32);
        {   RC_LANE();
#pragma unroll
            for (int mt = 0; mt < 2; ++mt) { const LAS bf16* arow = abuf + (16 * mt + fr) * 264 + 8 * fq;
                if (half == 0) { f32x4 aw = {0.f, 0.f, 0.f, 0.f}, aa = aw;
#pragma unroll
                    for (int ks = 0; ks < 2; ++ks) { aw = __builtin_amdgcn_mfma_f32_16x16x32_bf16(*(const LAS bf16x8*)(arow + 32 * ks), Bq[ks], aw, 0, 0, 0);
                        aa = __builtin_amdgcn_mfma_f32_16x16x32_bf16(*(const LAS bf16x8*)(arow + 64 + 32 * ks), Bq[2 + ks], aa, 0, 0, 0); }
#pragma unroll
                    for (int r = 0; r < 4; ++r) { const int tok = 16 * mt + 4 * fq + r, n = nt * 16 + fr; lor[(tok * 3 + 0) * 64 + n] = aw[r]; lor[(tok * 3 + 1) * 64 + n] = aa[r]; }
                } else { f32x4 ag = {0.f, 0.f, 0.f, 0.f};
#pragma unroll
                    for (int ks = 0; ks < 4; ++ks) ag = __builtin_amdgcn_mfma_f32_16x16x32_bf16(*(const LAS bf16x8*)(arow + 128 + 32 * ks), Bq[ks], ag, 0, 0, 0);
#pragma unroll
                    for (int r = 0; r < 4; ++r) { const int tok = 16 * mt + 4 * fq + r, n = nt * 16 + fr; lor[(tok * 3 + 2) * 64 + n] = ag[r]; } } }
        }
        __syncthreads();
        float e_lw[4], e_a[4], e_kn[4], e_kp[4], e_r[4];
        { RC_LANE();
#pragma unroll
        for (int u = 0; u < 4; ++u) { const int t = 4 * wv + u;
            const float wl = lor[(t * 3 + 0) * 64 + lane], al = lor[(t * 3 + 1) * 64 + lane], gl = lor[(t * 3 + 2) * 64 + lane];
            const float wlog = -fsoftplus(-(w0c + wl)) - 0.5f; e_lw[u] = -fexp(wlog);
            e_a[u] = fsigmoid(a0c + al); const float kr = kraw[t * 64 + lane];
            e_kn[u] = kr * kkc * RN[t]; e_kp[u] = kr * (1.f + (e_a[u] - 1.f) * kac); e_r[u] = rf[t * 64 + lane];
            LW[t * 64 + lane] = e_lw[u]; PG[t * 64 + lane] = gl; PV[t * 64 + lane] = vf[t * 64 + lane]; PR[t * 64 + lane] = e_r[u]; PK[t * 64 + lane] = e_kp[u]; } }
        __syncthreads();
        {   RC_LANE(); const int sub = wv >> 2, tl0 = 4 * (wv & 3); float cum = 0.f, cumA[4] = {0.f, 0.f, 0.f, 0.f};
#pragma unroll
            for (int i = 0; i < 16; ++i) { cum += LW[(16 * sub + i) * 64 + lane];
#pragma unroll
                for (int u = 0; u < 4; ++u) if (i == tl0 + u) cumA[u] = cum; }
            const float cumC = cum;
#pragma unroll
            for (int u = 0; u < 4; ++u) { const int t = 4 * wv + u, tl = tl0 + u; const float ct = cumA[u];
                const float gm = fexp(ct - e_lw[u]), gi = fexp(-ct), gt = fexp(ct), gr = fexp(cumC - ct);
                const float ah = -e_kn[u] * gm, bh = e_kn[u] * e_a[u] * gi, kh = e_kp[u] * gi, rh = e_r[u] * gt, bt = e_kn[u] * e_a[u] * gr, kt = e_kp[u] * gr;
                AH[t * 72 + lane] = (bf16)f2bf(ah); BH[t * 72 + lane] = (bf16)f2bf(bh); KH[t * 72 + lane] = (bf16)f2bf(kh); RH[t * 72 + lane] = (bf16)f2bf(rh);
                AHT[sub * 1024 + lane * 16 + tl] = (bf16)f2bf(ah); BTT[sub * 1024 + lane * 16 + tl] = (bf16)f2bf(bt); KTT[sub * 1024 + lane * 16 + tl] = (bf16)f2bf(kt); VT[sub * 1024 + lane * 16 + tl] = (bf16)f2bf(PV[t * 64 + lane]); }
            if ((wv & 3) == 0) GC[sub * 64 + lane] = fexp(cumC);
        }
        __syncthreads();
        if (wv < 4 && !(F.omask & (1 << 22))) { RC_LANE(); const int e = wv;
#pragma unroll 1
          for (int sub = 0; sub < 2; ++sub) {
            const LAS bf16* AHs = AH + 16 * sub * 72; const LAS bf16* BHs = BH + 16 * sub * 72; const LAS bf16* KHs = KH + 16 * sub * 72; const LAS bf16* RHs = RH + 16 * sub * 72;
            const LAS bf16* AHTs = AHT + sub * 1024; const LAS bf16* BTTs = BTT + sub * 1024; const LAS bf16* KTTs = KTT + sub * 1024; const LAS bf16* VTs = VT + sub * 1024;
            bf16x8 fa[2], fb[2], fk[2], fr8[2];
#pragma unroll
            for (int ks = 0; ks < 2; ++ks) { fa[ks] = *(const LAS bf16x8*)(AHs + fr * 72 + 32 * ks + 8 * fq); fb[ks] = *(const LAS bf16x8*)(BHs + fr * 72 + 32 * ks + 8 * fq);
                fk[ks] = *(const LAS bf16x8*)(KHs + fr * 72 + 32 * ks + 8 * fq); fr8[ks] = *(const LAS bf16x8*)(RHs + fr * 72 + 32 * ks + 8 * fq); }
            const f32x4 z4 = {0.f, 0.f, 0.f, 0.f};
            f32x4 N = z4, NT = z4, Nak = z4, Nrb = z4, Nrk = z4;
#pragma unroll
            for (int ks = 0; ks < 2; ++ks) { N = __builtin_amdgcn_mfma_f32_16x16x32_bf16(fb[ks], fa[ks], N, 0, 0, 0); NT = __builtin_amdgcn_mfma_f32_16x16x32_bf16(fa[ks], fb[ks], NT, 0, 0, 0);
                Nak = __builtin_amdgcn_mfma_f32_16x16x32_bf16(fk[ks], fa[ks], Nak, 0, 0, 0); Nrb = __builtin_amdgcn_mfma_f32_16x16x32_bf16(fb[ks], fr8[ks], Nrb, 0, 0, 0);
                Nrk = __builtin_amdgcn_mfma_f32_16x16x32_bf16(fk[ks], fr8[ks], Nrk, 0, 0, 0); }
#pragma unroll
            for (int r = 0; r < 4; ++r) { const int rw = 4 * fq + r; if (!(rw < fr)) { N[r] = 0.f; Nak[r] = 0.f; } if (!(rw > fr)) NT[r] = 0.f; if (!(rw <= fr)) { Nrb[r] = 0.f; Nrk[r] = 0.f; } }
            const bf16x4s n_ = cvt4(N), nt_ = cvt4(NT);
            const f32x4 N2 = mfma16(nt_, n_, z4), N2T = mfma16(n_, nt_, z4);
            const bf16x4s n2_ = cvt4(N2), n2t_ = cvt4(N2T);
            const f32x4 N4 = mfma16(n2t_, n2_, z4), N4T = mfma16(n2_, n2t_, z4);
            const f32x4 N8 = mfma16(cvt4(N4T), cvt4(N4), z4);
            const f32x4 UT = mfma16(cvt4(add_eye(N2, fq, fr)), cvt4(add_eye(NT, fq, fr)), z4);
            const f32x4 WT = mfma16(cvt4(add_eye(N4, fq, fr)), cvt4(UT), z4);
            const f32x4 T = mfma16(cvt4(WT), cvt4(add_eye(N8, fq, fr)), z4);
            const bf16x4s t_ = cvt4(T);
            bf16x4s p1[4];
#pragma unroll
            for (int kt = 0; kt < 4; ++kt) p1[kt] = cvt4(mfma16(*(const LAS bf16x4s*)(AHTs + (16 * kt + fr) * 16 + 4 * fq), t_, z4));
            const bf16x4s vtf = *(const LAS bf16x4s*)(VTs + (16 * e + fr) * 16 + 4 * fq);
            const f32x4 nakv = mfma16(cvt4(Nak), vtf, z4);
            f32x4 sa = mfma16(t_, cvt4(nakv), z4);
            f32x4 o = mfma16(cvt4(Nrk), vtf, z4);
            bf16x4s sb[4];
#pragma unroll
            for (int kt = 0; kt < 4; ++kt) sb[kt] = cvt4(ST[kt]);
#pragma unroll
            for (int kt = 0; kt < 4; ++kt) { sa = mfma16(p1[kt], sb[kt], sa); o = mfma16(*(const LAS bf16x4s*)(RHs + fr * 72 + 16 * kt + 4 * fq), sb[kt], o); }
            const bf16x4s sab = cvt4(sa);
            o = mfma16(cvt4(Nrb), sab, o);
#pragma unroll
            for (int r = 0; r < 4; ++r) OB[(16 * sub + 4 * fq + r) * 64 + 16 * e + fr] = o[r];
#pragma unroll
            for (int kt = 0; kt < 4; ++kt) { const f32x4 g4 = *(const LAS f32x4*)(GC + 64 * sub + 16 * kt + 4 * fq); f32x4 a = ST[kt] * g4;
                a = mfma16(*(const LAS bf16x4s*)(BTTs + (16 * kt + fr) * 16 + 4 * fq), sab, a); a = mfma16(*(const LAS bf16x4s*)(KTTs + (16 * kt + fr) * 16 + 4 * fq), vtf, a); ST[kt] = a; }
          }
        } else if (t0 + 32 < SEQ && wv >= 4 && !(F.omask & (1 << 23))) { RC_E1(pb); }
        __syncthreads();
        pb ^= 1;
    }
    RC_POST(SEQ - 32);
    if ((F.omask & OM_B_S) && wv < 4) { RC_LANE(); float* o = F.p_b_S() + ((size_t)(l * NB + b) * 8 + h) * 4096;
#pragma unroll
        for (int kt = 0; kt < 4; ++kt) *(f32x4*)(o + (size_t)(16 * wv + fr) * 64 + 16 * kt + 4 * fq) = ST[kt]; }
    __syncthreads();
#undef RC_ZCOLJ
#undef RC_LANE
#undef RC_PREFETCH
#undef RC_E1
#undef RC_POST
}
template <int KIND>
__device__ __forceinline__ void small_gemm(Frame& F, const bf16* A, int lda, const bf16* Bt, int N, int K, const float* xold, float* ssq_out) {
    const int tid = opaque_tid(F), lane = tid & 63, wv = __builtin_amdgcn_readfirstlane(tid >> 6), fq = lane >> 4, fr = lane & 15;
    LAS float* part = (LAS float*)F.lds;
    const int ntiles = 8 * (N / 64), kw = K / 8, nks = kw / 32;
    const int erow = tid >> 3, ec8 = (tid & 7) * 8;
    for (int tile = F.bid; tile < ntiles; tile += F.G) {
        const int rb = tile & 7, cb = tile >> 3; const int row0 = MP + 64 * rb, col0 = 64 * cb;
        float m8[8];
#pragma unroll
        for (int j = 0; j < 8; ++j) m8[j] = 0.f;
        constexpr int NB_ = (KIND == 1) ? 3 : 1;
#pragma unroll 1
        for (int br = 0; br < NB_; ++br) {
            const bf16* Ab = A + (size_t)(row0 + fr) * lda + wv * kw + 8 * fq + ((KIND == 1) ? (br == 0 ? ZA_G : (br == 1 ? ZB_R : ZC_G)) : 0);
            const bf16* Bb = Bt + (size_t)(KIND == 1 ? br * 1024 : 0) * K + (size_t)(col0 + fr) * K + wv * kw + 8 * fq;
            f32x4 acc[4][4];
#pragma unroll
            for (int m = 0; m < 4; ++m)
#pragma unroll
                for (int n = 0; n < 4; ++n) acc[m][n] = (f32x4){0.f, 0.f, 0.f, 0.f};
            bf16x8 a[4], b[4];
#pragma unroll
            for (int u = 0; u < 4; ++u) { a[u] = *(const bf16x8*)(Ab + (size_t)16 * u * lda); b[u] = *(const bf16x8*)(Bb + (size_t)16 * u * K); }
            for (int ks = 1; ks < nks; ++ks) {
                bf16x8 na[4], nb[4];
#pragma unroll
                for (int u = 0; u < 4; ++u) { na[u] = *(const bf16x8*)(Ab + (size_t)16 * u * lda + 32 * ks); nb[u] = *(const bf16x8*)(Bb + (size_t)16 * u * K + 32 * ks); }
#pragma unroll
                for (int m = 0; m < 4; ++m)
#pragma unroll
                    for (int n = 0; n < 4; ++n) acc[m][n] = __builtin_amdgcn_mfma_f32_16x16x32_bf16(a[m], b[n], acc[m][n], 0, 0, 0);
#pragma unroll
                for (int u = 0; u < 4; ++u) { a[u] = na[u]; b[u] = nb[u]; }
            }
#pragma unroll
            for (int m = 0; m < 4; ++m)
#pragma unroll
                for (int n = 0; n < 4; ++n) acc[m][n] = __builtin_amdgcn_mfma_f32_16x16x32_bf16(a[m], b[n], acc[m][n], 0, 0, 0);
#pragma unroll
            for (int m = 0; m < 4; ++m)
#pragma unroll
                for (int n = 0; n < 4; ++n)
#pragma unroll
                    for (int r = 0; r < 4; ++r) part[wv * 4096 + (16 * m + 4 * fq + r) * 64 + 16 * n + fr] = acc[m][n][r];
            __syncthreads();
            float v[8];
#pragma unroll
            for (int j = 0; j < 8; ++j) v[j] = 0.f;
#pragma unroll
            for (int w = 0; w < 8; ++w) { const f32x4 p0 = *(const LAS f32x4*)(part + w * 4096 + erow * 64 + ec8), p1 = *(const LAS f32x4*)(part + w * 4096 + erow * 64 + ec8 + 4);
                v[0] += p0[0]; v[1] += p0[1]; v[2] += p0[2]; v[3] += p0[3]; v[4] += p1[0]; v[5] += p1[1]; v[6] += p1[2]; v[7] += p1[3]; }
            if (KIND == 1) { const int col = col0 + ec8; const v4u gw = *(const v4u*)(F.Z() + (size_t)(row0 + erow) * NZ + pg8::gate_col(br * 4 + (col >> 8)) + (col & 255));
                m8[0] += bflo(gw.x) * v[0]; m8[1] += bfhi(gw.x) * v[1]; m8[2] += bflo(gw.y) * v[2]; m8[3] += bfhi(gw.y) * v[3];
                m8[4] += bflo(gw.z) * v[4]; m8[5] += bfhi(gw.z) * v[5]; m8[6] += bflo(gw.w) * v[6]; m8[7] += bfhi(gw.w) * v[7]; }
            else {
#pragma unroll
                for (int j = 0; j < 8; ++j) m8[j] = v[j]; }
            __syncthreads();
        }
        const int row = row0 + erow, col = col0 + ec8;
        if (KIND == 0 || KIND == 3) { const float rs = pg8::row_rstd(F.SSQ(), row); float o[8];
#pragma unroll
            for (int j = 0; j < 8; ++j) { float x = m8[j] * rs; if (KIND == 0) x = fsigmoid(x); else { x = fmaxf(x, 0.f); x = x * x; } o[j] = x; }
            v4u w; w.x = pg8::cvt_pk_bf16(o[0], o[1]); w.y = pg8::cvt_pk_bf16(o[2], o[3]); w.z = pg8::cvt_pk_bf16(o[4], o[5]); w.w = pg8::cvt_pk_bf16(o[6], o[7]);
            if (KIND == 0) *(v4u*)(F.Z() + (size_t)row * NZ + pg8::gate_col(col >> 8) + (col & 255)) = w; else *(v4u*)(F.Z() + (size_t)row * DFF + col) = w;
        } else if (KIND == 1) {
            v4u w; w.x = pg8::cvt_pk_bf16(m8[0], m8[1]); w.y = pg8::cvt_pk_bf16(m8[2], m8[3]); w.z = pg8::cvt_pk_bf16(m8[4], m8[5]); w.w = pg8::cvt_pk_bf16(m8[6], m8[7]);
            *(v4u*)(F.Mb() + (size_t)row * D + col) = w;
        } else {
            const f32x4* xo = (const f32x4*)(xold + (size_t)(row - MP) * D + col); const f32x4 x0 = xo[0] + (f32x4){m8[0], m8[1], m8[2], m8[3]}, x1 = xo[1] + (f32x4){m8[4], m8[5], m8[6], m8[7]};
            f32x4* yo = (f32x4*)(F.y_x() + (size_t)row * D + col); yo[0] = x0; yo[1] = x1;
            v4u w; w.x = pg8::cvt_pk_bf16(x0[0], x0[1]); w.y = pg8::cvt_pk_bf16(x0[2], x0[3]); w.z = pg8::cvt_pk_bf16(x1[0], x1[1]); w.w = pg8::cvt_pk_bf16(x1[2], x1[3]);
            *(v4u*)(F.XB() + (size_t)row * D + col) = w;
            float ss = (x0[0] * x0[0] + x0[1] * x0[1]) + (x0[2] * x0[2] + x0[3] * x0[3]) + (x1[0] * x1[0] + x1[1] * x1[1]) + (x1[2] * x1[2] + x1[3] * x1[3]);
            ss = sum8(ss); if ((tid & 7) == 0) ssq_out[(size_t)row * 16 + cb] = ss;
        }
    }
}
struct Args { const float* in[38]; float* out; unsigned char* ws; int ph_lo, ph_hi, omask, pad; };
constexpr int PH_PER_LAYER = 10, PH_FINAL = 2 * PH_PER_LAYER, PH_END = PH_FINAL + 1;
constexpr int CW_BAR = 4096;

__global__ void __launch_bounds__(NTHR, 2) hybrid_fwd(Args args) {
    extern __shared__ __attribute__((aligned(16))) unsigned char lds_raw[];
    Frame F;
    F.lds = (LAS unsigned char*)lds_raw;
    F.tid = threadIdx.x; F.lane = F.tid & 63; F.wave = __builtin_amdgcn_readfirstlane(F.tid >> 6);
    F.G = gridDim.x; F.bid = blockIdx.x; F.omask = args.omask;
    static_assert(offsetof(Args, out) == 304 && offsetof(Args, ws) == 312, "kernarg layout used by LAUNDER");
    { const CAS unsigned char* _kp = (const CAS unsigned char*)__builtin_amdgcn_kernarg_segment_ptr(); F.in = (const float* const CAS*)_kp; F.out = args.out; F.ws = args.ws; }
    unsigned char* ws = args.ws;
    volatile LAS unsigned* MISC = (volatile LAS unsigned*)(F.lds + MISC_OFF);
    if (F.tid < 64) MISC[F.tid] = 0u;
    __syncthreads();
    { const unsigned xcc = xb_xcc_id(); if (threadIdx.x == 0) { (void)xb_add(&((unsigned*)(ws + WS_CTL) + CW_BAR)[XB_XCNT(xcc)], 1u);
        if (F.G <= 64 || F.bid >= 64) (void)xb_add(&((unsigned*)(ws + WS_CTL) + CW_BAR + XCD_BAR_WORDS)[XB_XCNT(xcc)], 1u);
        if (F.G > 128 && F.bid >= 96) (void)xb_add(&((unsigned*)(ws + WS_CTL) + CW_BAR + 2 * XCD_BAR_WORDS)[XB_XCNT(xcc)], 1u); } }
    const int lo = args.ph_lo, hi = args.ph_hi;
    const int G = F.G, bid = F.bid;

#define LAUNDER() do { int _t = threadIdx.x; asm volatile("" : "+v"(_t)); F.tid = _t; F.lane = _t & 63; F.wave = __builtin_amdgcn_readfirstlane(_t >> 6); \
        const CAS unsigned char* _kp = (const CAS unsigned char*)__builtin_amdgcn_kernarg_segment_ptr(); asm volatile("" : "+s"(_kp)); \
        F.in = (const float* const CAS*)_kp; F.out = *(float* const CAS*)(_kp + 304); F.ws = *(unsigned char* const CAS*)(_kp + 312); } while (0)
#define MAIN_BAR() do { XcdBarrier _b; _b.bar = (unsigned*)(args.ws + WS_CTL) + CW_BAR; _b.x = xb_xcc_id(); _b.st = (volatile LAS unsigned*)(F.lds + MISC_OFF) + 8; _b.nparts = (unsigned)G; xcd_barrier(_b); } while (0)
#define PHASE_BEGIN(p) if (lo <= (p) && (p) < hi && !((args.omask & 512) && ((p) % 10 >= 2 && (p) % 10 <= 4)) && !((args.omask & 1024) && (p) % 10 == 1)) { if ((p) > lo) MAIN_BAR(); LAUNDER();
#define PHASE_END }
    if (args.omask & (1 << 24)) { for (int i = 0; i < 16; ++i) MAIN_BAR(); }
    for (int l = 0; l < 2; ++l) {
        const int p0 = l * PH_PER_LAYER;
        PHASE_BEGIN(p0 + 0) p0_weights(F, l); if (l == 0) p0_xb(F); PHASE_END
        PHASE_BEGIN(p0 + 1)
            pg8::Gemm g{F.XB(), D, F.WIN(), D}; pg8::Order S; S.init(MROWS, NZ, G, bid, 1, (size_t)256 * D * 2, (size_t)256 * D * 2);
            pg8::EpiRowScale<0> E{F.Z(), NZ, F.SSQ(), F.lds};
            pg8::gemm_phase<pg8::EpiRowScale<0>, pg8::Order, true, true>(F.lds, g, S, E);
        PHASE_END
        PHASE_BEGIN(p0 + 2) p2_misc(F, l); PHASE_END
        PHASE_BEGIN(p0 + 3)
            if (bid < 64 && !(args.omask & 2048)) { const int b = bid >> 3, h = bid & 7;
                rwkv_chain_chunked(F, l, b, h); }
            const bool few = (G <= 64); const bool in_sub = few || bid >= 64; const int me = few ? bid : bid - 64, np = few ? G : G - 64;
            if (in_sub) {
#define SUB_BAR() do { XcdBarrier barB; barB.bar = (unsigned*)(F.ws + WS_CTL) + CW_BAR + XCD_BAR_WORDS; barB.x = xb_xcc_id(); barB.st = (volatile LAS unsigned*)(F.lds + MISC_OFF) + 10; barB.nparts = (unsigned)np; xcd_barrier(barB); LAUNDER(); } while (0)
                const int skip = (args.omask >> 13) & 15; const bool do_items = !(args.omask & 4096), do_p2 = (lo <= p0 + 4 && p0 + 4 < hi && !(args.omask & (1 << 20)));
                constexpr int N_AP = NB * 32 * 4, N_CP = NB * 32, N_CS = 8, N_GS = NSB * 4, N_RS = NSB * 8;
                if (do_items && !(skip & 1)) for (int it = me; it < N_AP; it += np) gdn_prep_unit(F, l, it >> 7, (it >> 2) & 31, it & 3);
                SUB_BAR();
                const int nscan = (np > 64) ? 32 : 0;
                if (me < nscan) { if (do_p2) gdn_scan_unit(F, l, me >> 2, me & 3); }
                else if (do_items) { for (int it = me - nscan; it < N_CP + N_CS + N_GS + N_RS; it += np - nscan) { int r = it;
                    if (r < N_CP) { if (!(skip & 2)) rglru_prep_unit<false>(F, l, r >> 5, r & 31); continue; } r -= N_CP;
                    if (r < N_CS) { if (!(skip & 2)) rglru_prep_unit<true>(F, l, r, 0); continue; } r -= N_CS;
                    if (r < N_GS) { if (!(skip & 4)) gdn_sample_unit(F, l, r >> 2, r & 3); continue; } r -= N_GS;
                    if (!(skip & 8)) { const int sb = r >> 3, h = r & 7;
                      rwkv_unit(F, l, MP + sb * TS, TS, h, F.in[4] + (((size_t)l * NSB + sb) * 8 + h) * 4096, F.in[5] + ((size_t)l * NSB + sb) * 1792, F.s_b_S() + (((size_t)l * NSB + sb) * 8 + h) * 4096); } } }
                if (nscan == 0) { if (do_p2) for (int it = me; it < 32; it += np) gdn_scan_unit(F, l, it >> 2, it & 3);
                    SUB_BAR();
                    if (do_p2) for (int it = me; it < NB * 32; it += np) rglru_fix_unit(F, l, it >> 5, it & 31); }
                else if (me >= nscan) {
                    { XcdBarrier barC; barC.bar = (unsigned*)(F.ws + WS_CTL) + CW_BAR + 2 * XCD_BAR_WORDS; barC.x = xb_xcc_id(); barC.st = (volatile LAS unsigned*)(F.lds + MISC_OFF) + 12; barC.nparts = (unsigned)(np - nscan); xcd_barrier(barC); LAUNDER(); }
                    if (do_p2) for (int it = me - nscan; it < NB * 32; it += np - nscan) rglru_fix_unit(F, l, it >> 5, it & 31); }
#undef SUB_BAR
            }
        PHASE_END
        PHASE_BEGIN(p0 + 5)
            pg8::Gemm g{F.XB(), D, F.WIN() + (size_t)NZ * D, D}; pg8::Order S; S.init(MP, NGATE, G, bid, 1, (size_t)256 * D * 2, (size_t)256 * D * 2);
            pg8::EpiRowScale<1> E{F.Z(), NZ, F.SSQ(), F.lds};
            pg8::gemm_phase<pg8::EpiRowScale<1>, pg8::Order, true, true>(F.lds, g, S, E);
            small_gemm<0>(F, F.XB(), D, F.WIN() + (size_t)NZ * D, NGATE, D, nullptr, nullptr);
        PHASE_END
        PHASE_BEGIN(p0 + 6)
            static_assert(ZA_G * 2 == 3072 && ZB_R * 2 == 4096 && ZC_G * 2 == 8704, "branch A-operand column offsets are hard-wired in pg8::Order::next");
            pg8::Gemm g{F.Z(), NZ, F.WBR(), 512}; pg8::Order S; S.init(MP, D, G, bid, 3, (size_t)256 * NZ * 2, (size_t)256 * 512 * 2);
            pg8::EpiBranch E{F.Mb(), F.Z(), NZ};
            pg8::gemm_phase<pg8::EpiBranch, pg8::Order, true, true>(F.lds, g, S, E);
            small_gemm<1>(F, F.Z(), NZ, F.WBR(), D, 512, nullptr, nullptr);
        PHASE_END
        PHASE_BEGIN(p0 + 7)
            pg8::Gemm g{F.Mb(), D, F.WOUT(), D}; pg8::Order S; S.init(MP, D, G, bid, 1, (size_t)256 * D * 2, (size_t)256 * D * 2);
            pg8::EpiRes E{l == 0 ? F.in[0] : F.y_x(), l == 0 ? F.in[1] : F.y_x() + (size_t)MP * D, F.y_x(), F.XB(), F.SSQ()};
            pg8::gemm_phase<pg8::EpiRes, pg8::Order, true, true>(F.lds, g, S, E);
            small_gemm<2>(F, F.Mb(), D, F.WOUT(), D, D, l == 0 ? F.in[1] : F.y_x() + (size_t)MP * D, F.SSQ());
        PHASE_END
        PHASE_BEGIN(p0 + 8)
            pg8::Gemm g{F.XB(), D, F.WUP(), D}; pg8::Order S; S.init(MP, DFF, G, bid, 1, (size_t)256 * D * 2, (size_t)256 * D * 2);
            pg8::EpiRowScale<2> E{F.Z(), DFF, F.SSQ(), F.lds};
            pg8::gemm_phase<pg8::EpiRowScale<2>, pg8::Order, true, true>(F.lds, g, S, E);
            small_gemm<3>(F, F.XB(), D, F.WUP(), DFF, D, nullptr, nullptr);
        PHASE_END
        PHASE_BEGIN(p0 + 9)
            pg8::Gemm g{F.Z(), DFF, F.WDN(), DFF}; pg8::Order S; S.init(MP, D, G, bid, 1, (size_t)256 * DFF * 2, (size_t)256 * DFF * 2);
            pg8::EpiRes E{F.y_x(), F.y_x() + (size_t)MP * D, F.y_x(), F.XB(), F.SSQ()};
            pg8::gemm_phase<pg8::EpiRes, pg8::Order, true, true>(F.lds, g, S, E);
            small_gemm<2>(F, F.Z(), DFF, F.WDN(), D, DFF, F.y_x() + (size_t)MP * D, F.SSQ());
        PHASE_END
    }
    if (args.omask & 256) { MAIN_BAR(); LAUNDER();
        const int c0 = args.omask >> 16; const int gw = bid * NWAVES + F.wave, NGW = G * NWAVES;
        for (int m = gw; m < MROWS; m += NGW) { const bf16* src = (c0 == 9999) ? F.Mb() + (size_t)m * D : F.Z() + (size_t)m * NZ + c0; float* dst = F.y_x() + (size_t)m * D;
            for (int j = F.lane; j < D / 2; j += 64) { const unsigned w = ((const unsigned*)src)[j]; dst[2 * j] = bflo(w); dst[2 * j + 1] = bfhi(w); } }
    }
    if ((lo <= PH_FINAL && PH_FINAL < hi) || (args.omask & 128)) { MAIN_BAR(); LAUNDER();
        const float* fg = F.in[37]; const int gw = bid * NWAVES + F.wave, NGW = G * NWAVES;
        for (int m = gw; m < MROWS; m += NGW) { f32x4* xp = (f32x4*)(F.y_x() + (size_t)m * D) + F.lane * 4; f32x4 v[4]; float s = 0.f;
#pragma unroll
            for (int j = 0; j < 4; ++j) { v[j] = xp[j]; s += (v[j][0] * v[j][0] + v[j][1] * v[j][1]) + (v[j][2] * v[j][2] + v[j][3] * v[j][3]); }
            const float rs = __builtin_amdgcn_rsqf(wave_sum(s) * (1.f / D) + EPS);
#pragma unroll
            for (int j = 0; j < 4; ++j) { const f32x4 gg = ((const f32x4*)fg)[F.lane * 4 + j]; xp[j] = v[j] * rs * gg; } }
    PHASE_END
#undef LAUNDER
#undef MAIN_BAR
#undef PHASE_BEGIN
#undef PHASE_END
}

static int fast_launch(void* const* d_in, void* d_out, void* d_ws, size_t ws_size, hipStream_t stream, int ph_lo, int ph_hi, int omask) {
    static int grid = 0;
    if (grid == 0) {
        if (ws_size < WS_END) { fprintf(stderr, "kernel_launch: needs %zu bytes of workspace, got %zu\n", (size_t)WS_END, ws_size); grid = -1; return -1; }
        int dev = 0, cus = 0, per_cu = 0;
        if (hipGetDevice(&dev) != hipSuccess || hipDeviceGetAttribute(&cus, hipDeviceAttributeMultiprocessorCount, dev) != hipSuccess) { grid = -1; return -1; }
        if (hipFuncSetAttribute((const void*)hybrid_fwd, hipFuncAttributeMaxDynamicSharedMemorySize, LDS_BYTES) != hipSuccess) { fprintf(stderr, "kernel_launch: hipFuncSetAttribute failed\n"); grid = -1; return -1; }
        if (hipOccupancyMaxActiveBlocksPerMultiprocessor(&per_cu, (const void*)hybrid_fwd, NTHR, LDS_BYTES) != hipSuccess || per_cu < 1) fprintf(stderr, "kernel_launch: occupancy query says %d blocks per CU\n", per_cu);
        (void)hipGetLastError();
        grid = cus;
        fprintf(stderr, "kernel_launch: grid %d, ws %zu\n", grid, ws_size);
    }
    if (grid < 0) return -1;
    if (hipMemsetAsync((char*)d_ws + WS_CTL, 0, CTL_ZERO_BYTES, stream) != hipSuccess) return -1;
    Args a{};
    for (int i = 0; i < 38; ++i) a.in[i] = (const float*)d_in[i];
    a.out = (float*)d_out; a.ws = (unsigned char*)d_ws; a.ph_lo = ph_lo; a.ph_hi = ph_hi; a.omask = omask; a.pad = 0;
    hipLaunchKernelGGL(hybrid_fwd, dim3(grid), dim3(NTHR), LDS_BYTES, stream, a);
    return 0;
}
extern "C" void kernel_launch(void* const* d_in, const int* in_sizes, int n_in, void* d_out, int out_size, void* d_ws, size_t ws_size, hipStream_t stream) {
    fast_launch(d_in, d_out, d_ws, ws_size, stream, 0, 21, 127);
}
```

Measured before the change: 2.596 ms.

## Blocked MFMA triangular solve in GDN prep plus RWKV prep micro-optimizations

```diff
diff --git a/kernel.hip b/kernel.hip
--- a/kernel.hip
+++ b/kernel.hip
@@ -594,34 +594,41 @@
         for (int j = 0; j < 8; ++j) Sout[(size_t)sv * 64 + sk0 + j] = S[j]; }
 }
 
-template <int I> struct SolveRows {
-    static __device__ __forceinline__ void run(float (&X)[64], const LAS float* Lm, const LAS bf16* src, const LAS float* gcs, int cc, bool isk) {
-        SolveRows<I - 1>::run(X, Lm, src, gcs, cc, isk);
-        const float eg = gcs[128 + I]; float r = bf2f(src[I * 136 + cc]) * gcs[64 + I] * (isk ? eg : 1.0f);
-#pragma unroll
-        for (int j4 = 0; j4 < (I + 3) / 4; ++j4) { const f32x4 lv = *(const LAS f32x4*)(Lm + I * 64 + 4 * j4);
-#pragma unroll
-            for (int e = 0; e < 4; ++e) if (4 * j4 + e < I) r -= lv[e] * X[4 * j4 + e]; }
-        X[I] = r; asm volatile("" ::: "memory"); }
-};
-template <> struct SolveRows<-1> { static __device__ __forceinline__ void run(float (&)[64], const LAS float*, const LAS bf16*, const LAS float*, int, bool) {} };
-constexpr int AP_Q = 0, AP_K = 17408, AP_V = 34816, AP_L = 52224, AP_AT = 68608, AP_GC = 77824;
+typedef short bf16x4s __attribute__((ext_vector_type(4)));
+__device__ __forceinline__ f32x4 mfma16(bf16x4s a, bf16x4s b, f32x4 c) { return __builtin_amdgcn_mfma_f32_16x16x16bf16_1k(a, b, c, 0, 0, 0); }
+__device__ __forceinline__ bf16x4s cvt4(const f32x4 a) { const v2u w = {pg8::cvt_pk_bf16(a[0], a[1]), pg8::cvt_pk_bf16(a[2], a[3])}; return __builtin_bit_cast(bf16x4s, w); }
+__device__ __forceinline__ bf16x8 frag_perm(const LAS bf16* rowp) {
+    const bf16x4 lo = *(const LAS bf16x4*)rowp, hi = *(const LAS bf16x4*)(rowp + 16);
+    return (bf16x8){lo[0], lo[1], lo[2], lo[3], hi[0], hi[1], hi[2], hi[3]};
+}
+constexpr int AP_Q = 0, AP_K = 17408, AP_V = 34816, AP_L = 52224, AP_AT = 68608, AP_GC = 77824, AP_LB = 78848, AP_T = 88064, AP_CW = 90112;
+__device__ __forceinline__ void gdn_prep_weights(Frame& F, int l, int h) {
+    const int tid = opaque_tid(F); const float* conv_w = F.in[10] + (size_t)l * 4 * 1536; LAS float* cw = (LAS float*)(F.lds + AP_CW);
+    for (int i = tid; i < 4 * 384; i += NTHR) { const int tap = i / 384, r = i - tap * 384; cw[i] = conv_w[tap * 1536 + (r >> 7) * 512 + h * 128 + (r & 127)]; }
+    __syncthreads();
+}
 __device__ __forceinline__ void gdn_prep_unit(Frame& F, int l, int b, int c, int h) {
     const int tid = opaque_tid(F), lane = tid & 63, wv = __builtin_amdgcn_readfirstlane(tid >> 6);
     LAS bf16* qs = (LAS bf16*)(F.lds + AP_Q); LAS bf16* ks = (LAS bf16*)(F.lds + AP_K); LAS bf16* vs = (LAS bf16*)(F.lds + AP_V);
     LAS float* Lm = (LAS float*)(F.lds + AP_L); LAS bf16* at = (LAS bf16*)(F.lds + AP_AT); LAS float* gcs = (LAS float*)(F.lds + AP_GC);
-    const float* conv_w = F.in[10] + (size_t)l * 4 * 1536;
+    LAS bf16* Lb = (LAS bf16*)(F.lds + AP_LB); LAS bf16* Tb = (LAS bf16*)(F.lds + AP_T); const LAS float* cw = (const LAS float*)(F.lds + AP_CW);
     const size_t t0 = (size_t)b * SEQ + 64 * c; const int unit = (b * 32 + c) * 4 + h;
     {   const int tok = tid >> 3, cg = tid & 7;
-#pragma unroll
-        for (int seg = 0; seg < 3; ++seg) { const int col = seg * 512 + h * 128 + cg * 16; float acc[16];
+        v4u xin[3][4][2];
+#pragma unroll
+        for (int tap = 0; tap < 4; ++tap) { const int j = tok + tap - 3; const bool ok = (j >= 0) || (c > 0);
+            const bf16* rowp = (j >= 0) ? F.Z() + (t0 + j) * NZ + h * 128 + cg * 16 : F.HALO_A() + ((size_t)(b * 33 + c) * 3 + (3 + j)) * 1536 + h * 128 + cg * 16;
+#pragma unroll
+            for (int seg = 0; seg < 3; ++seg) { v4u x0 = {0u, 0u, 0u, 0u}, x1 = x0;
+                if (ok) { const v4u* p = (const v4u*)(rowp + seg * 512); x0 = p[0]; x1 = p[1]; }
+                xin[seg][tap][0] = x0; xin[seg][tap][1] = x1; } }
+#pragma unroll
+        for (int seg = 0; seg < 3; ++seg) { float acc[16];
 #pragma unroll
             for (int e = 0; e < 16; ++e) acc[e] = 0.f;
 #pragma unroll
-            for (int tap = 0; tap < 4; ++tap) { const int j = tok + tap - 3; v4u x0 = {0u, 0u, 0u, 0u}, x1 = x0;
-                if (j >= 0) { const v4u* p = (const v4u*)(F.Z() + (t0 + j) * NZ + col); x0 = p[0]; x1 = p[1]; }
-                else if (c > 0) { const v4u* p = (const v4u*)(F.HALO_A() + ((size_t)(b * 33 + c) * 3 + (3 + j)) * 1536 + col); x0 = p[0]; x1 = p[1]; }
-                const f32x4* wp = (const f32x4*)(conv_w + tap * 1536 + col); const f32x4 wa = wp[0], wb = wp[1], wc = wp[2], wd = wp[3];
+            for (int tap = 0; tap < 4; ++tap) { const v4u x0 = xin[seg][tap][0], x1 = xin[seg][tap][1];
+                const LAS f32x4* wp = (const LAS f32x4*)(cw + tap * 384 + seg * 128 + cg * 16); const f32x4 wa = wp[0], wb = wp[1], wc = wp[2], wd = wp[3];
                 acc[0] += bflo(x0.x) * wa[0]; acc[1] += bfhi(x0.x) * wa[1]; acc[2] += bflo(x0.y) * wa[2]; acc[3] += bfhi(x0.y) * wa[3];
                 acc[4] += bflo(x0.z) * wb[0]; acc[5] += bfhi(x0.z) * wb[1]; acc[6] += bflo(x0.w) * wb[2]; acc[7] += bfhi(x0.w) * wb[3];
                 acc[8] += bflo(x1.x) * wc[0]; acc[9] += bfhi(x1.x) * wc[1]; acc[10] += bflo(x1.y) * wc[2]; acc[11] += bfhi(x1.y) * wc[3];
@@ -651,41 +658,70 @@
             if (nt <= mt) { const LAS bf16* Br = ks + (nt * 16 + fr) * 136 + 8 * fq;
 #pragma unroll
                 for (int kst = 0; kst < 4; ++kst) acc = __builtin_amdgcn_mfma_f32_16x16x32_bf16(*(const LAS bf16x8*)(Ar + 32 * kst), *(const LAS bf16x8*)(Br + 32 * kst), acc, 0, 0, 0); }
-#pragma unroll
-            for (int r = 0; r < 4; ++r) { const int i = mt * 16 + 4 * fq + r, j = nt * 16 + fr; const float dec = fexp(fminf(gcs[i] - gcs[j], 0.f));
-                if (p == 0) Lm[i * 64 + j] = (i > j) ? gcs[64 + i] * acc[r] * dec : 0.f;
-                else at[i * 72 + j] = (bf16)f2bf((i >= j) ? acc[r] * dec : 0.f); } }
+            if (p == 1 || nt <= mt) {
+#pragma unroll
+                for (int r = 0; r < 4; ++r) { const int i = mt * 16 + 4 * fq + r, j = nt * 16 + fr; const float dec = fexp(fminf(gcs[i] - gcs[j], 0.f));
+                    if (p == 0) { const float lv = (i > j) ? gcs[64 + i] * acc[r] * dec : 0.f; if (nt == mt) Lm[i * 64 + j] = lv; else Lb[i * 72 + j] = (bf16)f2bf(-lv); }
+                    else at[i * 72 + j] = (bf16)f2bf((i >= j) ? acc[r] * dec : 0.f); } } }
     }
     __syncthreads();
-    if (tid < 256) {
-        float X[64]; const int cc = tid & 127;
-        SolveRows<63>::run(X, Lm, (tid < 128) ? vs : ks, gcs, cc, tid >= 128);
-        if (tid < 128) {
-#pragma unroll
-            for (int i = 0; i < 64; ++i) F.Z()[(t0 + i) * NZ + ZA_V + h * 128 + cc] = (bf16)f2bf(X[i]); }
-        else {
-#pragma unroll
-            for (int i = 0; i < 64; ++i) F.GW()[(size_t)unit * 8192 + i * 128 + cc] = (bf16)f2bf(X[i]); }
+    if (wv == 0) { const int blk = lane >> 4, e = lane & 15; float t[16];
+#pragma unroll
+        for (int r = 0; r < 16; ++r) { float s = (r == e) ? 1.f : 0.f; const LAS float* Lr = Lm + (16 * blk + r) * 64 + 16 * blk;
+#pragma unroll
+            for (int m4 = 0; m4 < (r + 3) / 4; ++m4) { const f32x4 lv = *(const LAS f32x4*)(Lr + 4 * m4);
+#pragma unroll
+                for (int e2 = 0; e2 < 4; ++e2) if (4 * m4 + e2 < r) s -= lv[e2] * t[4 * m4 + e2]; }
+            t[r] = s; }
+#pragma unroll
+        for (int r = 0; r < 16; ++r) Tb[blk * 256 + r * 16 + e] = (bf16)f2bf(t[r]);
     } else {
-        const int t2 = tid - 256;
-        for (int ch = t2; ch < 1024; ch += 256) { const int i = ch >> 4, d0 = (ch & 15) * 8; const v4u q = *(const LAS v4u*)(qs + i * 136 + d0); const float e = gcs[128 + i];
+        const int t2 = tid - 64;
+        for (int ch = t2; ch < 1024; ch += 448) { const int i = ch >> 4, d0 = (ch & 15) * 8; const v4u q = *(const LAS v4u*)(qs + i * 136 + d0); const float e = gcs[128 + i];
             v4u o; o.x = pk2(bflo(q.x) * e, bfhi(q.x) * e); o.y = pk2(bflo(q.y) * e, bfhi(q.y) * e); o.z = pk2(bflo(q.z) * e, bfhi(q.z) * e); o.w = pk2(bflo(q.w) * e, bfhi(q.w) * e);
             *(v4u*)(F.Z() + (t0 + i) * NZ + ZA_Q + h * 128 + d0) = o; }
-        for (int ch = t2; ch < 1024; ch += 256) { const int kd = ch >> 3, tg = ch & 7; float v[8];
+        for (int ch = t2; ch < 1024; ch += 448) { const int kd = ch >> 3, tg = ch & 7; float v[8];
 #pragma unroll
             for (int j = 0; j < 8; ++j) v[j] = bf2f(ks[(8 * tg + j) * 136 + kd]) * gcs[192 + 8 * tg + j];
             v4u o; o.x = pk2(v[0], v[1]); o.y = pk2(v[2], v[3]); o.z = pk2(v[4], v[5]); o.w = pk2(v[6], v[7]);
             *(v4u*)(F.Z() + (t0 + (kd >> 1)) * NZ + ZA_K + h * 128 + (kd & 1) * 64 + 8 * tg) = o; }
-        for (int ch = t2; ch < 512; ch += 256) { const int i = ch >> 3, j0 = (ch & 7) * 8; *(v4u*)(F.GATT() + (size_t)unit * 4096 + i * 64 + j0) = *(const LAS v4u*)(at + i * 72 + j0); }
+        for (int ch = t2; ch < 512; ch += 448) { const int i = ch >> 3, j0 = (ch & 7) * 8; *(v4u*)(F.GATT() + (size_t)unit * 4096 + i * 64 + j0) = *(const LAS v4u*)(at + i * 72 + j0); }
     }
     __syncthreads();
+    {   int ln = lane; asm volatile("" : "+v"(ln)); const int fq = ln >> 4, fr = ln & 15;
+        LAS bf16* src = ((wv < 4) ? vs : ks) + 32 * (wv & 3) + fr; const bool isk = wv >= 4;
+        float rsc[4][4];
+#pragma unroll
+        for (int i = 0; i < 4; ++i)
+#pragma unroll
+            for (int r = 0; r < 4; ++r) { const int row = 16 * i + 4 * fq + r; const float eg = gcs[128 + row]; rsc[i][r] = gcs[64 + row] * (isk ? eg : 1.0f); }
+        bf16x4s Tf[4];
+#pragma unroll
+        for (int i = 0; i < 4; ++i) Tf[i] = *(const LAS bf16x4s*)(Tb + i * 256 + fr * 16 + 4 * fq);
+        const bf16x4s L10 = *(const LAS bf16x4s*)(Lb + (16 + fr) * 72 + 4 * fq), L32 = *(const LAS bf16x4s*)(Lb + (48 + fr) * 72 + 32 + 4 * fq);
+        const bf16x8 L2 = frag_perm(Lb + (32 + fr) * 72 + 4 * fq), L3 = frag_perm(Lb + (48 + fr) * 72 + 4 * fq);
+        const f32x4 z4 = {0.f, 0.f, 0.f, 0.f};
+#pragma unroll
+        for (int g = 0; g < 2; ++g) { f32x4 R[4];
+#pragma unroll
+            for (int i = 0; i < 4; ++i)
+#pragma unroll
+                for (int r = 0; r < 4; ++r) R[i][r] = bf2f(src[(16 * i + 4 * fq + r) * 136 + 16 * g]) * rsc[i][r];
+            const bf16x4s X0 = cvt4(mfma16(Tf[0], cvt4(R[0]), z4));
+            const bf16x4s X1 = cvt4(mfma16(Tf[1], cvt4(mfma16(L10, X0, R[1])), z4));
+            const bf16x8 X01 = {X0[0], X0[1], X0[2], X0[3], X1[0], X1[1], X1[2], X1[3]};
+            const bf16x4s X2 = cvt4(mfma16(Tf[2], cvt4(__builtin_amdgcn_mfma_f32_16x16x32_bf16(L2, X01, R[2], 0, 0, 0)), z4));
+            const bf16x4s X3 = cvt4(mfma16(Tf[3], cvt4(mfma16(L32, X2, __builtin_amdgcn_mfma_f32_16x16x32_bf16(L3, X01, R[3], 0, 0, 0))), z4));
+            const int col = 32 * (wv & 3) + 16 * g + fr;
+            bf16* dstp = isk ? F.GW() + (size_t)unit * 8192 + col : F.Z() + t0 * NZ + ZA_V + h * 128 + col; const size_t ldo = isk ? 128 : NZ;
+#pragma unroll
+            for (int r = 0; r < 4; ++r) { dstp[(size_t)(4 * fq + r) * ldo] = (bf16)X0[r]; dstp[(size_t)(16 + 4 * fq + r) * ldo] = (bf16)X1[r];
+                dstp[(size_t)(32 + 4 * fq + r) * ldo] = (bf16)X2[r]; dstp[(size_t)(48 + 4 * fq + r) * ldo] = (bf16)X3[r]; } }
+    }
+    __syncthreads();
 }
 
 constexpr int AS_W = 0, AS_QG = 17408, AS_U = 34816, AS_KT = 52224, AS_AT = 70656, AS_G = 79872, AS_PS = 97280, AS_RS = 99328;
-__device__ __forceinline__ bf16x8 frag_perm(const LAS bf16* rowp) {
-    const bf16x4 lo = *(const LAS bf16x4*)rowp, hi = *(const LAS bf16x4*)(rowp + 16);
-    return (bf16x8){lo[0], lo[1], lo[2], lo[3], hi[0], hi[1], hi[2], hi[3]};
-}
 __device__ __forceinline__ bf16x8 pack_acc(const f32x4 a, const f32x4 b) {
     const unsigned w0 = pg8::cvt_pk_bf16(a[0], a[1]), w1 = pg8::cvt_pk_bf16(a[2], a[3]), w2 = pg8::cvt_pk_bf16(b[0], b[1]), w3 = pg8::cvt_pk_bf16(b[2], b[3]);
     const v4u w = {w0, w1, w2, w3}; return __builtin_bit_cast(bf16x8, w);
@@ -909,9 +945,6 @@
         for (int t = 0; t < 16; ++t) F.Z()[(t0 + tb + t) * NZ + ZC_G + ch] = (bf16)f2bf(a1[t] * carry + a2[t]); }
     if (c == 31 && (F.omask & OM_C_H)) { const float* cs = F.CSUM() + ((size_t)(b * 32 + 31) * 512 + ch) * 2; (F.p_c_h() + (size_t)(l * NB + b) * 512)[ch] = cs[0] * carry + cs[1]; }
 }
-typedef short bf16x4s __attribute__((ext_vector_type(4)));
-__device__ __forceinline__ f32x4 mfma16(bf16x4s a, bf16x4s b, f32x4 c) { return __builtin_amdgcn_mfma_f32_16x16x16bf16_1k(a, b, c, 0, 0, 0); }
-__device__ __forceinline__ bf16x4s cvt4(const f32x4 a) { const v2u w = {pg8::cvt_pk_bf16(a[0], a[1]), pg8::cvt_pk_bf16(a[2], a[3])}; return __builtin_bit_cast(bf16x4s, w); }
 constexpr int RC_ABUF = 0, RC_RF = 16896, RC_KRAW = 25088, RC_VF = 33280, RC_LOR = 41472, RC_LW = 66048, RC_PV = 74240, RC_PG = 82432, RC_PR = 90624, RC_PK = 98816,
               RC_AH = 107008, RC_BH = 111616, RC_KH = 116224, RC_RH = 120832, RC_AHT = 125440, RC_BTT = 129536, RC_KTT = 133632, RC_VT = 137728, RC_GC = 141824, RC_RN = 142336, RC_OB = 142464, RC_PREV = 150656, RC_MU = 154240;
 __device__ __forceinline__ f32x4 add_eye(f32x4 x, int fq, int fr) {
@@ -1007,23 +1040,28 @@
 #pragma unroll
         for (int u = 0; u < 4; ++u) { const int t = 4 * wv + u;
             const float wl = lor[(t * 3 + 0) * 64 + lane], al = lor[(t * 3 + 1) * 64 + lane], gl = lor[(t * 3 + 2) * 64 + lane];
-            const float wlog = -fsoftplus(-(w0c + wl)) - 0.5f; e_lw[u] = -fexp(wlog);
+            e_lw[u] = -0.6065306597126334f * fsigmoid(w0c + wl);
             e_a[u] = fsigmoid(a0c + al); const float kr = kraw[t * 64 + lane];
             e_kn[u] = kr * kkc * RN[t]; e_kp[u] = kr * (1.f + (e_a[u] - 1.f) * kac); e_r[u] = rf[t * 64 + lane];
             LW[t * 64 + lane] = e_lw[u]; PG[t * 64 + lane] = gl; PV[t * 64 + lane] = vf[t * 64 + lane]; PR[t * 64 + lane] = e_r[u]; PK[t * 64 + lane] = e_kp[u]; } }
         __syncthreads();
-        {   RC_LANE(); const int sub = wv >> 2, tl0 = 4 * (wv & 3); float cum = 0.f, cumA[4] = {0.f, 0.f, 0.f, 0.f};
-#pragma unroll
-            for (int i = 0; i < 16; ++i) { cum += LW[(16 * sub + i) * 64 + lane];
-#pragma unroll
-                for (int u = 0; u < 4; ++u) if (i == tl0 + u) cumA[u] = cum; }
-            const float cumC = cum;
-#pragma unroll
-            for (int u = 0; u < 4; ++u) { const int t = 4 * wv + u, tl = tl0 + u; const float ct = cumA[u];
+        {   RC_LANE(); const int sub = wv >> 2, tl0 = 4 * (wv & 3); float cum = 0.f, c4 = 0.f, c8 = 0.f, c12 = 0.f;
+#pragma unroll
+            for (int i = 0; i < 16; ++i) { cum += LW[(16 * sub + i) * 64 + lane]; if (i == 3) c4 = cum; if (i == 7) c8 = cum; if (i == 11) c12 = cum; }
+            const float cumC = cum; float ct = (tl0 == 0) ? 0.f : ((tl0 == 4) ? c4 : ((tl0 == 8) ? c8 : c12));
+            float ah[4], bh[4], kh[4], rh[4], bt[4], kt[4], pv[4];
+#pragma unroll
+            for (int u = 0; u < 4; ++u) { const int t = 4 * wv + u; ct += e_lw[u];
                 const float gm = fexp(ct - e_lw[u]), gi = fexp(-ct), gt = fexp(ct), gr = fexp(cumC - ct);
-                const float ah = -e_kn[u] * gm, bh = e_kn[u] * e_a[u] * gi, kh = e_kp[u] * gi, rh = e_r[u] * gt, bt = e_kn[u] * e_a[u] * gr, kt = e_kp[u] * gr;
-                AH[t * 72 + lane] = (bf16)f2bf(ah); BH[t * 72 + lane] = (bf16)f2bf(bh); KH[t * 72 + lane] = (bf16)f2bf(kh); RH[t * 72 + lane] = (bf16)f2bf(rh);
-                AHT[sub * 1024 + lane * 16 + tl] = (bf16)f2bf(ah); BTT[sub * 1024 + lane * 16 + tl] = (bf16)f2bf(bt); KTT[sub * 1024 + lane * 16 + tl] = (bf16)f2bf(kt); VT[sub * 1024 + lane * 16 + tl] = (bf16)f2bf(PV[t * 64 + lane]); }
+                ah[u] = -e_kn[u] * gm; bh[u] = e_kn[u] * e_a[u] * gi; kh[u] = e_kp[u] * gi; rh[u] = e_r[u] * gt; bt[u] = e_kn[u] * e_a[u] * gr; kt[u] = e_kp[u] * gr; pv[u] = PV[t * 64 + lane]; }
+#pragma unroll
+            for (int u2 = 0; u2 < 2; ++u2) { const int t = 4 * wv + 2 * u2;
+                const unsigned wa = pk2(ah[2 * u2], ah[2 * u2 + 1]), wb = pk2(bh[2 * u2], bh[2 * u2 + 1]), wk = pk2(kh[2 * u2], kh[2 * u2 + 1]), wr = pk2(rh[2 * u2], rh[2 * u2 + 1]);
+                AH[t * 72 + lane] = (bf16)(wa & 0xffffu); AH[(t + 1) * 72 + lane] = (bf16)(wa >> 16); BH[t * 72 + lane] = (bf16)(wb & 0xffffu); BH[(t + 1) * 72 + lane] = (bf16)(wb >> 16);
+                KH[t * 72 + lane] = (bf16)(wk & 0xffffu); KH[(t + 1) * 72 + lane] = (bf16)(wk >> 16); RH[t * 72 + lane] = (bf16)(wr & 0xffffu); RH[(t + 1) * 72 + lane] = (bf16)(wr >> 16); }
+            {   const int o = sub * 1024 + lane * 16 + tl0;
+                *(LAS v2u*)(AHT + o) = (v2u){pk2(ah[0], ah[1]), pk2(ah[2], ah[3])}; *(LAS v2u*)(BTT + o) = (v2u){pk2(bt[0], bt[1]), pk2(bt[2], bt[3])};
+                *(LAS v2u*)(KTT + o) = (v2u){pk2(kt[0], kt[1]), pk2(kt[2], kt[3])}; *(LAS v2u*)(VT + o) = (v2u){pk2(pv[0], pv[1]), pk2(pv[2], pv[3])}; }
             if ((wv & 3) == 0) GC[sub * 64 + lane] = fexp(cumC);
         }
         __syncthreads();
@@ -1213,7 +1251,7 @@
 #define SUB_BAR() do { XcdBarrier barB; barB.bar = (unsigned*)(F.ws + WS_CTL) + CW_BAR + XCD_BAR_WORDS; barB.x = xb_xcc_id(); barB.st = (volatile LAS unsigned*)(F.lds + MISC_OFF) + 10; barB.nparts = (unsigned)np; xcd_barrier(barB); LAUNDER(); } while (0)
                 const int skip = (args.omask >> 13) & 15; const bool do_items = !(args.omask & 4096), do_p2 = (lo <= p0 + 4 && p0 + 4 < hi && !(args.omask & (1 << 20)));
                 constexpr int N_AP = NB * 32 * 4, N_CP = NB * 32, N_CS = 8, N_GS = NSB * 4, N_RS = NSB * 8;
-                if (do_items && !(skip & 1)) for (int it = me; it < N_AP; it += np) gdn_prep_unit(F, l, it >> 7, (it >> 2) & 31, it & 3);
+                if (do_items && !(skip & 1)) { int cur_h = -1; for (int it = me; it < N_AP; it += np) { const int h = it & 3; if (h != cur_h) { gdn_prep_weights(F, l, h); cur_h = h; } gdn_prep_unit(F, l, it >> 7, (it >> 2) & 31, h); } }
                 SUB_BAR();
                 const int nscan = (np > 64) ? 32 : 0;
                 if (me < nscan) { if (do_p2) gdn_scan_unit(F, l, me >> 2, me & 3); }
@@ -1236,32 +1274,32 @@
             pg8::Gemm g{F.XB(), D, F.WIN() + (size_t)NZ * D, D}; pg8::Order S; S.init(MP, NGATE, G, bid, 1, (size_t)256 * D * 2, (size_t)256 * D * 2);
             pg8::EpiRowScale<1> E{F.Z(), NZ, F.SSQ(), F.lds};
             pg8::gemm_phase<pg8::EpiRowScale<1>, pg8::Order, true, true>(F.lds, g, S, E);
-            small_gemm<0>(F, F.XB(), D, F.WIN() + (size_t)NZ * D, NGATE, D, nullptr, nullptr);
+            if (!(args.omask & (1 << 25))) small_gemm<0>(F, F.XB(), D, F.WIN() + (size_t)NZ * D, NGATE, D, nullptr, nullptr);
         PHASE_END
         PHASE_BEGIN(p0 + 6)
             static_assert(ZA_G * 2 == 3072 && ZB_R * 2 == 4096 && ZC_G * 2 == 8704, "branch A-operand column offsets are hard-wired in pg8::Order::next");
             pg8::Gemm g{F.Z(), NZ, F.WBR(), 512}; pg8::Order S; S.init(MP, D, G, bid, 3, (size_t)256 * NZ * 2, (size_t)256 * 512 * 2);
             pg8::EpiBranch E{F.Mb(), F.Z(), NZ};
             pg8::gemm_phase<pg8::EpiBranch, pg8::Order, true, true>(F.lds, g, S, E);
-            small_gemm<1>(F, F.Z(), NZ, F.WBR(), D, 512, nullptr, nullptr);
+            if (!(args.omask & (1 << 25))) small_gemm<1>(F, F.Z(), NZ, F.WBR(), D, 512, nullptr, nullptr);
         PHASE_END
         PHASE_BEGIN(p0 + 7)
             pg8::Gemm g{F.Mb(), D, F.WOUT(), D}; pg8::Order S; S.init(MP, D, G, bid, 1, (size_t)256 * D * 2, (size_t)256 * D * 2);
             pg8::EpiRes E{l == 0 ? F.in[0] : F.y_x(), l == 0 ? F.in[1] : F.y_x() + (size_t)MP * D, F.y_x(), F.XB(), F.SSQ()};
             pg8::gemm_phase<pg8::EpiRes, pg8::Order, true, true>(F.lds, g, S, E);
-            small_gemm<2>(F, F.Mb(), D, F.WOUT(), D, D, l == 0 ? F.in[1] : F.y_x() + (size_t)MP * D, F.SSQ());
+            if (!(args.omask & (1 << 25))) small_gemm<2>(F, F.Mb(), D, F.WOUT(), D, D, l == 0 ? F.in[1] : F.y_x() + (size_t)MP * D, F.SSQ());
         PHASE_END
         PHASE_BEGIN(p0 + 8)
             pg8::Gemm g{F.XB(), D, F.WUP(), D}; pg8::Order S; S.init(MP, DFF, G, bid, 1, (size_t)256 * D * 2, (size_t)256 * D * 2);
             pg8::EpiRowScale<2> E{F.Z(), DFF, F.SSQ(), F.lds};
             pg8::gemm_phase<pg8::EpiRowScale<2>, pg8::Order, true, true>(F.lds, g, S, E);
-            small_gemm<3>(F, F.XB(), D, F.WUP(), DFF, D, nullptr, nullptr);
+            if (!(args.omask & (1 << 25))) small_gemm<3>(F, F.XB(), D, F.WUP(), DFF, D, nullptr, nullptr);
         PHASE_END
         PHASE_BEGIN(p0 + 9)
             pg8::Gemm g{F.Z(), DFF, F.WDN(), DFF}; pg8::Order S; S.init(MP, D, G, bid, 1, (size_t)256 * DFF * 2, (size_t)256 * DFF * 2);
             pg8::EpiRes E{F.y_x(), F.y_x() + (size_t)MP * D, F.y_x(), F.XB(), F.SSQ()};
             pg8::gemm_phase<pg8::EpiRes, pg8::Order, true, true>(F.lds, g, S, E);
-            small_gemm<2>(F, F.Z(), DFF, F.WDN(), D, DFF, F.y_x() + (size_t)MP * D, F.SSQ());
+            if (!(args.omask & (1 << 25))) small_gemm<2>(F, F.Z(), DFF, F.WDN(), D, DFF, F.y_x() + (size_t)MP * D, F.SSQ());
         PHASE_END
     }
     if (args.omask & 256) { MAIN_BAR(); LAUNDER();
```

After: 2.468 ms. 4.9% less time.
